# Kernel tuning notes

Measured on AMD Instinct MI355X. Metric: run time of the kernel, lower is better.

Reference implementation:

```python
"""Hybrid bidirectional encoder layer: Hymba-style parallel head groups (short gated convolution + grouped-query attention with QK-norm and 2-D axial rotary) sharing one input and one output projection, followed by a PEER product-key expert-retrieval channel mixer. 16 learned meta tokens are prepended to every sequence and dropped from the output.

Inputs:  x_prompt (BATCH, SEQ, D_MODEL), x_sample (DEC_BATCH, DEC_SEQ, D_MODEL), weights (leading DEPTH axis).
Outputs: (y_prompt (BATCH, SEQ, D_MODEL), y_sample (DEC_BATCH, DEC_SEQ, D_MODEL)).
"""
import jax, jax.numpy as jnp
from jax import lax

D_MODEL = 1024
BATCH = 16
SEQ = 2048
DEPTH = 1
DEC_BATCH = 8
DEC_SEQ = 2048

N_META = 16
GRID_W = 64
CONV_WIDTH = 512
CONV_GROUPS = 8
CONV_KERNEL = 3
N_HEADS = 8
N_KV_HEADS = 2
Q_PER_KV = N_HEADS // N_KV_HEADS
HEAD_DIM = 64
AXIS_DIM = HEAD_DIM // 2
ROPE_THETA = 10000.0
Q_BLOCK = 128
ATTN_WIDTH = N_HEADS * HEAD_DIM
KV_WIDTH = N_KV_HEADS * HEAD_DIM
MIX_WIDTH = CONV_WIDTH + ATTN_WIDTH
IN_WIDTH = 3 * CONV_WIDTH + ATTN_WIDTH + 2 * KV_WIDTH
IN_SPLITS = [CONV_WIDTH, 2 * CONV_WIDTH, 3 * CONV_WIDTH,
             3 * CONV_WIDTH + ATTN_WIDTH, 3 * CONV_WIDTH + ATTN_WIDTH + KV_WIDTH]
PEER_HEADS = 8
PEER_NKEYS = 128
PEER_EXPERTS = PEER_NKEYS * PEER_NKEYS
PEER_QDIM = 256
PEER_HALF = PEER_QDIM // 2
PEER_TOPK = 16
PEER_CHUNK = 256
EPS = 1e-6


def rmsnorm(x, g):
    x32 = x.astype(jnp.float32)
    y = x32 * lax.rsqrt(jnp.mean(x32 * x32, axis=-1, keepdims=True) + EPS)
    return (y * g.astype(jnp.float32)).astype(x.dtype)


def group_rmsnorm(x, g, n_groups):
    shp = x.shape
    x32 = x.astype(jnp.float32).reshape(shp[:-1] + (n_groups, shp[-1] // n_groups))
    y = x32 * lax.rsqrt(jnp.mean(x32 * x32, axis=-1, keepdims=True) + EPS)
    return (y.reshape(shp) * g.astype(jnp.float32)).astype(x.dtype)


def axial_rope_tables(n_tokens):
    rows = n_tokens // GRID_W
    row_ids = jnp.repeat(jnp.arange(rows, dtype=jnp.int32), GRID_W)
    col_ids = jnp.tile(jnp.arange(GRID_W, dtype=jnp.int32), rows)
    meta = jnp.zeros((N_META,), jnp.int32)
    row = jnp.concatenate([meta, row_ids]).astype(jnp.float32)
    col = jnp.concatenate([meta, col_ids]).astype(jnp.float32)
    freqs = ROPE_THETA ** (-jnp.arange(0, AXIS_DIM, 2, dtype=jnp.float32) / AXIS_DIM)
    ang_r = row[:, None] * freqs[None, :]
    ang_c = col[:, None] * freqs[None, :]
    return (jnp.cos(ang_r), jnp.sin(ang_r), jnp.cos(ang_c), jnp.sin(ang_c))


def _rotate(x, cos, sin):
    half = x.shape[-1] // 2
    x1, x2 = x[..., :half], x[..., half:]
    cos = cos[None, :, None, :]
    sin = sin[None, :, None, :]
    return jnp.concatenate([x1 * cos - x2 * sin, x2 * cos + x1 * sin], axis=-1)


def apply_axial_rope(x, tables):
    cos_r, sin_r, cos_c, sin_c = tables
    x32 = x.astype(jnp.float32)
    out = jnp.concatenate([_rotate(x32[..., :AXIS_DIM], cos_r, sin_r),
                           _rotate(x32[..., AXIS_DIM:], cos_c, sin_c)], axis=-1)
    return out.astype(x.dtype)


def attend_block(qb, k, v):
    s = jnp.einsum('bqgrd,bkgd->bgrqk', qb, k, preferred_element_type=jnp.float32) * (HEAD_DIM ** -0.5)
    p = jax.nn.softmax(s, axis=-1).astype(v.dtype)
    return jnp.einsum('bgrqk,bkgd->bqgrd', p, v)


def gqa_attention(q, k, v):
    Bx, L = q.shape[0], q.shape[1]
    n = L - N_META
    out_meta = attend_block(q[:, :N_META], k, v)
    q_real = q[:, N_META:].reshape(Bx, n // Q_BLOCK, Q_BLOCK, N_KV_HEADS, Q_PER_KV, HEAD_DIM)
    q_real = jnp.moveaxis(q_real, 1, 0)
    out_real = lax.map(lambda qb: attend_block(qb, k, v), q_real)
    out_real = jnp.moveaxis(out_real, 0, 1).reshape(Bx, n, N_KV_HEADS, Q_PER_KV, HEAD_DIM)
    return jnp.concatenate([out_meta, out_real], axis=1)


def depthwise_conv3(u, w):
    up = jnp.pad(u, ((0, 0), (1, 1), (0, 0)))
    return up[:, :-2] * w[0] + up[:, 1:-1] * w[1] + up[:, 2:] * w[2]


def peer_ffn(x, wq, subkeys, u_tab, v_tab):
    Bx, L, D = x.shape
    T = Bx * L
    xf = x.reshape(T, D)
    q = (xf @ wq).reshape(T, PEER_HEADS, 2, PEER_HALF)
    s = jnp.einsum('thpc,hpnc->thpn', q, subkeys, preferred_element_type=jnp.float32)
    sv, si = lax.top_k(s, PEER_TOPK)
    cand = (sv[..., 0, :, None] + sv[..., 1, None, :]).reshape(T, PEER_HEADS, PEER_TOPK * PEER_TOPK)
    cand_idx = (si[..., 0, :, None] * PEER_NKEYS + si[..., 1, None, :]).reshape(T, PEER_HEADS, PEER_TOPK * PEER_TOPK)
    cv, cp = lax.top_k(cand, PEER_TOPK)
    eidx = jnp.take_along_axis(cand_idx, cp, axis=-1)
    gates = jax.nn.softmax(cv, axis=-1).astype(x.dtype)
    pad = (-T) % PEER_CHUNK
    nc = (T + pad) // PEER_CHUNK
    xp = jnp.pad(xf, ((0, pad), (0, 0))).reshape(nc, PEER_CHUNK, D)
    ip = jnp.pad(eidx, ((0, pad), (0, 0), (0, 0))).reshape(nc, PEER_CHUNK, PEER_HEADS, PEER_TOPK)
    gp = jnp.pad(gates, ((0, pad), (0, 0), (0, 0))).reshape(nc, PEER_CHUNK, PEER_HEADS, PEER_TOPK)

    def chunk(args):
        xc, ic, gc = args
        uc = jnp.take(u_tab, ic, axis=0)
        a = jax.nn.gelu(jnp.einsum('thkd,td->thk', uc, xc), approximate=False) * gc
        vc = jnp.take(v_tab, ic, axis=0)
        return jnp.einsum('thk,thkd->td', a, vc)

    out = lax.map(chunk, (xp, ip, gp))
    return out.reshape(nc * PEER_CHUNK, D)[:T].reshape(Bx, L, D)


def layer(h, tables, norm_mix_g, w_in, conv_w, q_norm_g, k_norm_g, conv_out_g, attn_out_g,
          w_out, norm_ffn_g, peer_wq, peer_subkeys, peer_u, peer_v):
    Bx, L, _ = h.shape
    xn = rmsnorm(h, norm_mix_g)
    z = xn @ w_in
    gate_b, gate_c, hc, q, k, v = jnp.split(z, IN_SPLITS, axis=-1)
    y_conv = gate_b * depthwise_conv3(gate_c * hc, conv_w)
    y_conv = group_rmsnorm(y_conv, conv_out_g, CONV_GROUPS)
    q = rmsnorm(q.reshape(Bx, L, N_HEADS, HEAD_DIM), q_norm_g)
    k = rmsnorm(k.reshape(Bx, L, N_KV_HEADS, HEAD_DIM), k_norm_g)
    q = apply_axial_rope(q, tables).reshape(Bx, L, N_KV_HEADS, Q_PER_KV, HEAD_DIM)
    k = apply_axial_rope(k, tables)
    v = v.reshape(Bx, L, N_KV_HEADS, HEAD_DIM)
    y_attn = gqa_attention(q, k, v).reshape(Bx, L, ATTN_WIDTH)
    y_attn = group_rmsnorm(y_attn, attn_out_g, N_HEADS)
    h = h + jnp.concatenate([y_conv, y_attn], axis=-1) @ w_out
    h = h + peer_ffn(rmsnorm(h, norm_ffn_g), peer_wq, peer_subkeys, peer_u, peer_v)
    return h


def encode(x, meta_tokens, norm_mix_g, w_in, conv_w, q_norm_g, k_norm_g, conv_out_g, attn_out_g,
           w_out, norm_ffn_g, peer_wq, peer_subkeys, peer_u, peer_v):
    Bx, n, _ = x.shape
    meta = jnp.broadcast_to(meta_tokens.astype(x.dtype)[None], (Bx, N_META, D_MODEL))
    h = jnp.concatenate([meta, x], axis=1)
    tables = axial_rope_tables(n)
    for l in range(DEPTH):
        h = layer(h, tables, norm_mix_g[l], w_in[l], conv_w[l], q_norm_g[l], k_norm_g[l],
                  conv_out_g[l], attn_out_g[l], w_out[l], norm_ffn_g[l], peer_wq[l],
                  peer_subkeys[l], peer_u[l], peer_v[l])
    return h[:, N_META:]


def setup_inputs(seed: int = 0) -> dict:
    key = jax.random.key(seed)
    ks = jax.random.split(key, 16)
    nrm = jax.random.normal
    f32 = jnp.float32
    return {
        'x_prompt': nrm(ks[0], (BATCH, SEQ, D_MODEL), f32),
        'x_sample': nrm(ks[1], (DEC_BATCH, DEC_SEQ, D_MODEL), f32),
        'meta_tokens': nrm(ks[2], (N_META, D_MODEL), f32),
        'norm_mix_g': 1.0 + 0.05 * nrm(ks[3], (DEPTH, D_MODEL), f32),
        'w_in': nrm(ks[4], (DEPTH, D_MODEL, IN_WIDTH), f32) * D_MODEL ** -0.5,
        'conv_w': nrm(ks[5], (DEPTH, CONV_KERNEL, CONV_WIDTH), f32) * CONV_KERNEL ** -0.5,
        'q_norm_g': 1.0 + 0.05 * nrm(ks[6], (DEPTH, HEAD_DIM), f32),
        'k_norm_g': 1.0 + 0.05 * nrm(ks[7], (DEPTH, HEAD_DIM), f32),
        'conv_out_g': 1.0 + 0.05 * nrm(ks[8], (DEPTH, CONV_WIDTH), f32),
        'attn_out_g': 1.0 + 0.05 * nrm(ks[9], (DEPTH, ATTN_WIDTH), f32),
        'w_out': nrm(ks[10], (DEPTH, MIX_WIDTH, D_MODEL), f32) * MIX_WIDTH ** -0.5,
        'norm_ffn_g': 1.0 + 0.05 * nrm(ks[11], (DEPTH, D_MODEL), f32),
        'peer_wq': nrm(ks[12], (DEPTH, D_MODEL, PEER_HEADS * PEER_QDIM), f32) * D_MODEL ** -0.5,
        'peer_subkeys': nrm(ks[13], (DEPTH, PEER_HEADS, 2, PEER_NKEYS, PEER_HALF), f32) * PEER_HALF ** -0.5,
        'peer_u': nrm(ks[14], (DEPTH, PEER_EXPERTS, D_MODEL), f32) * D_MODEL ** -0.5,
        'peer_v': nrm(ks[15], (DEPTH, PEER_EXPERTS, D_MODEL), f32) * 0.25,
    }


def reference(x_prompt, x_sample, meta_tokens, norm_mix_g, w_in, conv_w, q_norm_g, k_norm_g,
              conv_out_g, attn_out_g, w_out, norm_ffn_g, peer_wq, peer_subkeys, peer_u, peer_v):
    y_prompt = encode(x_prompt, meta_tokens, norm_mix_g, w_in, conv_w, q_norm_g, k_norm_g,
                      conv_out_g, attn_out_g, w_out, norm_ffn_g, peer_wq, peer_subkeys, peer_u, peer_v)
    y_sample = encode(x_sample, meta_tokens, norm_mix_g, w_in, conv_w, q_norm_g, k_norm_g,
                      conv_out_g, attn_out_g, w_out, norm_ffn_g, peer_wq, peer_subkeys, peer_u, peer_v)
    return (y_prompt, y_sample)
```

## Files before the change

### kernel.hip

```cpp
#include <hip/hip_runtime.h>
#include <hip/hip_cooperative_groups.h>
#include <cstdint>
#include <cstdio>
namespace cg = cooperative_groups;

#ifndef MK_N_LAUNCHES
#define MK_N_LAUNCHES 1
#endif

typedef unsigned short bf16_t;
typedef short bf16x8 __attribute__((ext_vector_type(8)));
typedef float f32x4 __attribute__((ext_vector_type(4)));
typedef unsigned u32x4 __attribute__((ext_vector_type(4)));
typedef unsigned u32x2 __attribute__((ext_vector_type(2)));
#define LAS __attribute__((address_space(3)))

constexpr int NB = 24, NBP = 16, SEQ = 2048, DM = 1024, NTOK = NB * SEQ;
constexpr int NMETA = 16, INW = 2304, KROWS = 2112;
constexpr int NKEYS = SEQ + NMETA;
constexpr int PQ = 2048;
constexpr float EPS = 1e-6f;
constexpr float C2 = 0.125f * 1.4426950408889634f;
constexpr int NWAVES = 8, NTHR = 512;
constexpr int LDS_BYTES = 163840;
constexpr int NPHASE = 11;

constexpr size_t MiB = 1u << 20;
constexpr size_t WS_CTL = 0;
constexpr size_t WS_WIN = 1 * MiB;
constexpr size_t WS_WOUT = 6 * MiB;
constexpr size_t WS_WQ = 8 * MiB;
constexpr size_t WS_SUBK = 12 * MiB;
constexpr size_t WS_ZMETA = 12 * MiB + 512 * 1024;
constexpr size_t WS_ROPE = WS_ZMETA + 256 * 1024;
constexpr size_t WS_UT = 13 * MiB;
constexpr size_t WS_USC = 29 * MiB, WS_VSC = WS_USC + 64 * 1024;
constexpr size_t WS_SS = WS_USC + 256 * 1024;
constexpr size_t SLICE4 = (size_t)16384 * 128;
constexpr size_t WS_XA = 32 * MiB;
constexpr size_t WS_EI = WS_XA, WS_GT = WS_XA + 12 * MiB;
constexpr size_t WS_Z = 128 * MiB;
constexpr size_t WS_HB = WS_Z;
constexpr size_t WS_QP = WS_Z + 96 * MiB;
constexpr size_t WS_PB = WS_QP;
constexpr size_t WS_AB = WS_PB + (size_t)4 * 49152 * 128 * 4;
constexpr size_t WS_Q = 416 * MiB;
constexpr size_t WS_X8 = WS_Q;
constexpr size_t WS_KB = 464 * MiB;
constexpr size_t WS_VB = 477 * MiB;
constexpr size_t WS_END = 490 * MiB;
constexpr float X8SCALE = 8.0f;
constexpr float WQSCALE = 64.0f;
constexpr float A8SCALE = 256.0f;

struct Args {
    const float* xp; const float* xs; const float* meta; const float* g_mix; const float* w_in; const float* conv_w;
    const float* qg; const float* kg; const float* conv_g; const float* attn_g; const float* w_out; const float* g_ffn;
    const float* wq; const float* subk; const float* pu; const float* pv;
    float* out; unsigned char* ws; int ph_lo, ph_hi;
};

__device__ __forceinline__ unsigned f2bf(float f) { unsigned u = __builtin_bit_cast(unsigned, f); return (u + 0x7fffu + ((u >> 16) & 1u)) >> 16; }
typedef float f32x2_pk __attribute__((ext_vector_type(2))); typedef __bf16 bf16x2_pk __attribute__((ext_vector_type(2)));
__device__ __forceinline__ unsigned pk2(float lo, float hi) { const f32x2_pk v = {lo, hi}; const bf16x2_pk b = __builtin_convertvector(v, bf16x2_pk); return __builtin_bit_cast(unsigned, b); }
__device__ __forceinline__ float bflo(unsigned w) { return __builtin_bit_cast(float, w << 16); }
__device__ __forceinline__ float bfhi(unsigned w) { return __builtin_bit_cast(float, w & 0xffff0000u); }
__device__ __forceinline__ float bf2f(bf16_t h) { return __builtin_bit_cast(float, (unsigned)h << 16); }
__device__ __forceinline__ void unpack8(u32x4 w, float* f) {
    f[0] = bflo(w.x); f[1] = bfhi(w.x); f[2] = bflo(w.y); f[3] = bfhi(w.y); f[4] = bflo(w.z); f[5] = bfhi(w.z); f[6] = bflo(w.w); f[7] = bfhi(w.w);
}
__device__ __forceinline__ u32x4 pack8(const float* f) { u32x4 w; w.x = pk2(f[0], f[1]); w.y = pk2(f[2], f[3]); w.z = pk2(f[4], f[5]); w.w = pk2(f[6], f[7]); return w; }
__device__ __forceinline__ float wave_sum(float v) {
#pragma unroll
    for (int o = 1; o < 64; o <<= 1) v += __shfl_xor(v, o);
    return v;
}
__device__ __forceinline__ float wave_max(float v) {
#pragma unroll
    for (int o = 1; o < 64; o <<= 1) v = fmaxf(v, __shfl_xor(v, o));
    return v;
}
__device__ __forceinline__ const float* xrow_ptr(const Args& a, int r) { return r < NBP * SEQ ? a.xp + (size_t)r * DM : a.xs + (size_t)(r - NBP * SEQ) * DM; }

__device__ __forceinline__ int permin(int n  ) {
    if (n >= 512 && n < 1536) { const int hc = (n - 512) >> 9, c = (n - 512) & 511; return 512 + (c >> 7) * 256 + hc * 128 + (c & 127); }
    if (n >= 1536 && n < 2048) { const int c = n - 1536, hh = c >> 6, half = (c >> 5) & 1; return 1536 + 256 * (hh >> 2) + 128 * half + 32 * (hh & 3) + (c & 31); }
    if (n >= 2048) { const int c = n - 2048, s = c >> 6, half = (c >> 5) & 1; return 2048 + 128 * half + 32 * s + (c & 31); }
    return n; }
__device__ __forceinline__ void p0_transpose_item(const float* W, int K, int N, bf16_t* WT, float* scr, int item, int lane, const float* gk = nullptr  , bool dperm = false) {
    const int nblk = N / 32, kb = item / nblk, nb = item % nblk, k0 = 64 * kb, n0 = 32 * nb, nd0 = dperm ? permin(n0) : n0;
#pragma unroll 8
    for (int i = 0; i < 32; ++i) { const int kk = 2 * i + (lane >> 5); scr[kk * 33 + (lane & 31)] = W[(size_t)(k0 + kk) * N + n0 + (lane & 31)] * (gk ? gk[k0 + kk] : 1.0f); }
    asm volatile("s_waitcnt lgkmcnt(0)" ::: "memory");
    const int c = lane & 7;
#pragma unroll
    for (int j = 0; j < 4; ++j) { const int n = (lane >> 3) + 8 * j; const float* s = scr + (8 * c) * 33 + n;
        u32x4 o; o.x = pk2(s[0 * 33], s[1 * 33]); o.y = pk2(s[2 * 33], s[3 * 33]); o.z = pk2(s[4 * 33], s[5 * 33]); o.w = pk2(s[6 * 33], s[7 * 33]);
        *(u32x4*)(WT + (size_t)(nd0 + n) * K + k0 + 8 * c) = o; }
    asm volatile("s_waitcnt lgkmcnt(0)" ::: "memory");
}
__device__ __forceinline__ void p0_transpose_item_fp8(const float* W, int K, int N, unsigned char* WT, float* scr, int item, int lane, const float* gk, float wscale) {
    const int nblk = N / 32, kb = item / nblk, nb = item % nblk, k0 = 64 * kb, n0 = 32 * nb;
#pragma unroll 8
    for (int i = 0; i < 32; ++i) { const int kk = 2 * i + (lane >> 5); scr[kk * 33 + (lane & 31)] = W[(size_t)(k0 + kk) * N + n0 + (lane & 31)] * (gk[k0 + kk] * wscale); }
    asm volatile("s_waitcnt lgkmcnt(0)" ::: "memory");
    const int c = lane & 7;
#pragma unroll
    for (int j = 0; j < 4; ++j) { const int n = (lane >> 3) + 8 * j; const float* s = scr + (8 * c) * 33 + n;
        unsigned w0 = (unsigned)__builtin_amdgcn_cvt_pk_fp8_f32(s[0 * 33], s[1 * 33], 0, false); w0 = (unsigned)__builtin_amdgcn_cvt_pk_fp8_f32(s[2 * 33], s[3 * 33], (int)w0, true);
        unsigned w1 = (unsigned)__builtin_amdgcn_cvt_pk_fp8_f32(s[4 * 33], s[5 * 33], 0, false); w1 = (unsigned)__builtin_amdgcn_cvt_pk_fp8_f32(s[6 * 33], s[7 * 33], (int)w1, true);
        *(u32x2*)(WT + (size_t)(n0 + n) * K + k0 + 8 * c) = (u32x2){w0, w1}; }
    asm volatile("s_waitcnt lgkmcnt(0)" ::: "memory");
}
__device__ __forceinline__ void cast_region(const float* src, bf16_t* dst, size_t n, size_t gtid, size_t nthreads) {
    for (size_t i = gtid * 8; i < n; i += nthreads * 8) {
        const f32x4 a = *(const f32x4*)(src + i), b = *(const f32x4*)(src + i + 4);
        u32x4 o; o.x = pk2(a.x, a.y); o.y = pk2(a.z, a.w); o.z = pk2(b.x, b.y); o.w = pk2(b.z, b.w);
        *(u32x4*)(dst + i) = o;
    }
}
template <bool PERM64> __device__ __forceinline__ void table_fp4(const float* src, unsigned char* dst, float* scale, const float* gcol  , int gw, int NGW, int lane) {
    f32x4 v[4], vn[4], g[4];
#pragma unroll
    for (int j = 0; j < 4; ++j) g[j] = gcol ? *(const f32x4*)(gcol + lane * 16 + 4 * j) : (f32x4){1.f, 1.f, 1.f, 1.f};
    if (gw < 16384) {
#pragma unroll
        for (int j = 0; j < 4; ++j) v[j] = __builtin_nontemporal_load((const f32x4*)(src + (size_t)gw * DM + lane * 16 + 4 * j)); }
    for (int row = gw; row < 16384; row += NGW) {
        { const int rn = row + NGW < 16384 ? row + NGW : row;
#pragma unroll
          for (int j = 0; j < 4; ++j) vn[j] = __builtin_nontemporal_load((const f32x4*)(src + (size_t)rn * DM + lane * 16 + 4 * j)); }
        float m = 0.f;
#pragma unroll
        for (int j = 0; j < 4; ++j) { v[j] = v[j] * g[j]; m = fmaxf(fmaxf(m, fmaxf(fabsf(v[j].x), fabsf(v[j].y))), fmaxf(fabsf(v[j].z), fabsf(v[j].w))); }
        m = wave_max(m);
        const float s = fmaxf(m, 1e-30f) * (1.0f / 6.0f), inv = 1.0f / s;
        unsigned char* rowp = dst + (size_t)(lane >> 4) * SLICE4 + (size_t)row * 128;
        if (!PERM64) {
            unsigned w0 = 0u, w1 = 0u;
            w0 = __builtin_amdgcn_cvt_scalef32_pk_fp4_f32(w0, v[0].x * inv, v[0].y * inv, 1.0f, 0); w0 = __builtin_amdgcn_cvt_scalef32_pk_fp4_f32(w0, v[0].z * inv, v[0].w * inv, 1.0f, 1);
            w0 = __builtin_amdgcn_cvt_scalef32_pk_fp4_f32(w0, v[1].x * inv, v[1].y * inv, 1.0f, 2); w0 = __builtin_amdgcn_cvt_scalef32_pk_fp4_f32(w0, v[1].z * inv, v[1].w * inv, 1.0f, 3);
            w1 = __builtin_amdgcn_cvt_scalef32_pk_fp4_f32(w1, v[2].x * inv, v[2].y * inv, 1.0f, 0); w1 = __builtin_amdgcn_cvt_scalef32_pk_fp4_f32(w1, v[2].z * inv, v[2].w * inv, 1.0f, 1);
            w1 = __builtin_amdgcn_cvt_scalef32_pk_fp4_f32(w1, v[3].x * inv, v[3].y * inv, 1.0f, 2); w1 = __builtin_amdgcn_cvt_scalef32_pk_fp4_f32(w1, v[3].z * inv, v[3].w * inv, 1.0f, 3);
            *(u32x2*)(rowp + (lane & 15) * 8) = (u32x2){w0, w1};
        } else {
            unsigned char* gp = rowp + ((lane & 15) >> 2) * 32 + (lane & 3) * 2;
#pragma unroll
            for (int m = 0; m < 4; ++m) { unsigned wm = 0u;
                wm = __builtin_amdgcn_cvt_scalef32_pk_fp4_f32(wm, v[0][m] * inv, v[1][m] * inv, 1.0f, 0); wm = __builtin_amdgcn_cvt_scalef32_pk_fp4_f32(wm, v[2][m] * inv, v[3][m] * inv, 1.0f, 1);
                *(unsigned short*)(gp + 8 * m) = (unsigned short)wm; }
        }
        if (lane == 0) scale[row] = s;
#pragma unroll
        for (int j = 0; j < 4; ++j) v[j] = vn[j];
    }
}
__device__ __forceinline__ void p0_prologue(const Args& a, unsigned char* lds, int tid, int lane, int wave) {
    const int G = gridDim.x, gw = blockIdx.x * NWAVES + wave, NGW = G * NWAVES;
    float* ldsf = (float*)lds;
    if (blockIdx.x < INW / 64) {
        float* xm = ldsf;
        float* red = ldsf + 16 * 1024;
#pragma unroll
        for (int rr = 0; rr < 2; ++rr) { const int r = 2 * wave + rr; f32x4 v[4]; float ss = 0.f;
#pragma unroll
            for (int j = 0; j < 4; ++j) { v[j] = *(const f32x4*)(a.meta + (size_t)r * DM + (lane + 64 * j) * 4); ss += v[j].x * v[j].x + v[j].y * v[j].y + v[j].z * v[j].z + v[j].w * v[j].w; }
            const float rstd = 1.0f / sqrtf(wave_sum(ss) * (1.0f / DM) + EPS);
#pragma unroll
            for (int j = 0; j < 4; ++j) { const int c = (lane + 64 * j) * 4; const f32x4 g = *(const f32x4*)(a.g_mix + c); *(f32x4*)(xm + r * 1024 + c) = v[j] * rstd * g; }
        }
        __syncthreads();
        const int n0 = blockIdx.x * 64, k0 = wave * 128;
        float acc[16];
#pragma unroll
        for (int r = 0; r < 16; ++r) acc[r] = 0.f;
        for (int kb = k0; kb < k0 + 128; kb += 16) { float wv[16];
#pragma unroll
            for (int q = 0; q < 16; ++q) wv[q] = a.w_in[(size_t)(kb + q) * INW + n0 + lane];
#pragma unroll
            for (int q = 0; q < 16; ++q)
#pragma unroll
                for (int r = 0; r < 16; ++r) acc[r] += xm[r * 1024 + kb + q] * wv[q]; }
#pragma unroll
        for (int r = 0; r < 16; ++r) red[(wave * 16 + r) * 64 + lane] = acc[r];
        __syncthreads();
        float* zmeta = (float*)(a.ws + WS_ZMETA);
        for (int o = tid; o < 1024; o += NTHR) { const int r = o >> 6, c = o & 63; float s = 0.f;
#pragma unroll
            for (int w = 0; w < 8; ++w) s += red[(w * 16 + r) * 64 + c];
            zmeta[r * INW + n0 + c] = s; }
        __syncthreads();
    }
    if (blockIdx.x == INW / 64) {
        float* rope = (float*)(a.ws + WS_ROPE);
        for (int i = tid; i < 64 * 16; i += NTHR) { const int pos = i >> 4, f = i & 15;
            const float freq = exp2f(-(float)f * (13.287712379549449f / 16.0f)); const float rev = (float)pos * freq * 0.15915494309189535f; const float fr = rev - floorf(rev);
            rope[2 * i] = __builtin_amdgcn_cosf(fr); rope[2 * i + 1] = __builtin_amdgcn_sinf(fr); }
    }
    if ((int)blockIdx.x > INW / 64 || G <= INW / 64 + 1) {
        float* scr = ldsf + wave * (64 * 33);
        constexpr int I_IN = (DM / 64) * (INW / 32), I_OUT = (DM / 64) * (DM / 32), I_WQ = (DM / 64) * (PQ / 32);
        const int first = (G <= INW / 64 + 1) ? 0 : INW / 64 + 1, nw = (G - first) * NWAVES;
        for (int it = ((int)blockIdx.x - first) * NWAVES + wave; it < I_IN + I_OUT + I_WQ; it += nw) {
            int r = it;
            if (r < I_IN) { p0_transpose_item(a.w_in, DM, INW, (bf16_t*)(a.ws + WS_WIN), scr, r, lane, nullptr, true); continue; } r -= I_IN;
            if (r < I_OUT) { p0_transpose_item(a.w_out, DM, DM, (bf16_t*)(a.ws + WS_WOUT), scr, r, lane); continue; } r -= I_OUT;
            p0_transpose_item_fp8(a.wq, DM, PQ, a.ws + WS_WQ, scr, r, lane, a.g_ffn, WQSCALE);
        }
    }
    {
        const size_t gtid = (size_t)blockIdx.x * NTHR + tid, nth = (size_t)G * NTHR;
        cast_region(a.subk, (bf16_t*)(a.ws + WS_SUBK), (size_t)16 * 128 * 128, gtid, nth);
        for (size_t i = gtid; i < (size_t)NTOK; i += nth) ((float*)(a.ws + WS_SS))[i] = 0.f;
    }
    {
        bf16_t* XA = (bf16_t*)(a.ws + WS_XA);
        f32x4 g[4], v[4], vn[4];
#pragma unroll
        for (int j = 0; j < 4; ++j) g[j] = *(const f32x4*)(a.g_mix + (lane + 64 * j) * 4);
        if (gw < NTOK) { const float* xr = xrow_ptr(a, gw);
#pragma unroll
            for (int j = 0; j < 4; ++j) v[j] = __builtin_nontemporal_load((const f32x4*)(xr + (lane + 64 * j) * 4)); }
        for (int r = gw; r < NTOK; r += NGW) {
            { const float* xn = xrow_ptr(a, r + NGW < NTOK ? r + NGW : r);
#pragma unroll
              for (int j = 0; j < 4; ++j) vn[j] = __builtin_nontemporal_load((const f32x4*)(xn + (lane + 64 * j) * 4)); }
            float ss = 0.f;
#pragma unroll
            for (int j = 0; j < 4; ++j) ss += v[j].x * v[j].x + v[j].y * v[j].y + v[j].z * v[j].z + v[j].w * v[j].w;
            const float rstd = 1.0f / sqrtf(wave_sum(ss) * (1.0f / DM) + EPS);
#pragma unroll
            for (int j = 0; j < 4; ++j) { const int c = (lane + 64 * j) * 4; const f32x4 o = v[j] * rstd * g[j];
                u32x2 w; w.x = pk2(o.x, o.y); w.y = pk2(o.z, o.w); *(u32x2*)(XA + (size_t)r * DM + c) = w; }
#pragma unroll
            for (int j = 0; j < 4; ++j) v[j] = vn[j];
        }
    }
}

constexpr int ZW = 1024;
struct P2In { u32x4 w[4]; };
__device__ __forceinline__ void p2_load(P2In& in, const bf16_t* ZB, int r, int lane) {
    const int t = r & 2047, c0 = lane * 8; const bf16_t* zr = ZB + (size_t)r * ZW;
    const bf16_t* zp = (t > 0) ? zr - ZW : zr; const bf16_t* zn = (t < SEQ - 1) ? zr + ZW : zr;
    in.w[0] = *(const u32x4*)(zr + c0); in.w[1] = *(const u32x4*)(zr + 512 + c0); in.w[2] = *(const u32x4*)(zp + 512 + c0); in.w[3] = *(const u32x4*)(zn + 512 + c0);
}
__device__ __forceinline__ void p2_pass(const Args& a, int lane, int gw, int NGW) {
    const bf16_t* ZB = (const bf16_t*)(a.ws + WS_Z); const float* zmeta = (const float*)(a.ws + WS_ZMETA);
    bf16_t* XA = (bf16_t*)(a.ws + WS_XA);
    const int c0 = lane * 8;
    float cw0[8], cw1[8], cw2[8], cgn[8];
#pragma unroll
    for (int j = 0; j < 8; ++j) { cw0[j] = a.conv_w[c0 + j]; cw1[j] = a.conv_w[512 + c0 + j]; cw2[j] = a.conv_w[1024 + c0 + j]; cgn[j] = a.conv_g[c0 + j]; }
    P2In cur, nxt, nx2;
    if (gw < NTOK) { p2_load(cur, ZB, gw, lane); p2_load(nxt, ZB, gw + NGW < NTOK ? gw + NGW : gw, lane); }
    for (int it = gw; it < NTOK; it += NGW) {
        {
            const int r = it, t = r & 2047;
            { const int rn = it + 2 * NGW < NTOK ? it + 2 * NGW : it; p2_load(nx2, ZB, rn, lane); }
            float gb[8], uc[8], up[8], un[8];
            unpack8(cur.w[0], gb); unpack8(cur.w[1], uc); unpack8(cur.w[2], up);
            if (t == 0) {
#pragma unroll
                for (int j = 0; j < 8; ++j) up[j] = zmeta[15 * INW + 512 + c0 + j] * zmeta[15 * INW + 1024 + c0 + j]; }
            unpack8(cur.w[3], un);
#pragma unroll
            for (int j = 0; j < 8; ++j) un[j] = (t < SEQ - 1) ? un[j] : 0.f;
            float y[8], ss = 0.f;
#pragma unroll
            for (int j = 0; j < 8; ++j) { y[j] = gb[j] * (up[j] * cw0[j] + uc[j] * cw1[j] + un[j] * cw2[j]); ss += y[j] * y[j]; }
            ss += __shfl_xor(ss, 1); ss += __shfl_xor(ss, 2); ss += __shfl_xor(ss, 4);
            const float rstd = 1.0f / sqrtf(ss * (1.0f / 64.0f) + EPS);
#pragma unroll
            for (int j = 0; j < 8; ++j) y[j] = y[j] * rstd * cgn[j];
            *(u32x4*)(XA + (size_t)r * DM + c0) = pack8(y);
            cur = nxt; nxt = nx2;
        }
    }
}
__device__ __forceinline__ void kv_meta_rows(const Args& a, int lane, int gw, int NGW) {
    const float* zmeta = (const float*)(a.ws + WS_ZMETA); bf16_t* KB = (bf16_t*)(a.ws + WS_KB); bf16_t* VB = (bf16_t*)(a.ws + WS_VB);
    const int i = lane & 7;
    for (int it = NTOK + gw; it < NTOK + NB * 64; it += NGW) {
        {
            const int it2 = it - NTOK, b = it2 >> 6, j64 = it2 & 63; const int l16 = lane & 15, g = l16 >> 3;
            float k[8], v[8];
            if (j64 < NMETA) {
                const float* zm = zmeta + j64 * INW; float ss = 0.f;
#pragma unroll
                for (int j = 0; j < 8; ++j) { k[j] = zm[2048 + l16 * 8 + j]; v[j] = zm[2176 + l16 * 8 + j]; ss += k[j] * k[j]; }
                ss += __shfl_xor(ss, 1); ss += __shfl_xor(ss, 2); ss += __shfl_xor(ss, 4);
                const float rstd = 1.0f / sqrtf(ss * (1.0f / 64.0f) + EPS);
#pragma unroll
                for (int j = 0; j < 8; ++j) k[j] = k[j] * rstd * a.kg[i * 8 + j];
            } else {
#pragma unroll
                for (int j = 0; j < 8; ++j) { k[j] = 0.f; v[j] = 0.f; }
            }
            const size_t krow = ((size_t)(b * 2 + g) * KROWS + SEQ + j64) * 64 + i * 8;
            if (lane < 16) *(u32x4*)(KB + krow) = pack8(k);
            else if (lane < 32) *(u32x4*)(VB + krow) = pack8(v);
        }
    }
}

typedef float f32x16 __attribute__((ext_vector_type(16)));
__device__ __forceinline__ void ce_desc(float& a, float& b) { float h, l; asm("v_max_f32_e32 %0, %1, %2" : "=v"(h) : "v"(a), "v"(b)); asm("v_min_f32_e32 %0, %1, %2" : "=v"(l) : "v"(a), "v"(b)); a = h; b = l; }
__device__ __forceinline__ float vmaxf(float a, float b) { float h; asm("v_max_f32_e32 %0, %1, %2" : "=v"(h) : "v"(a), "v"(b)); return h; }
template <int N> __device__ __forceinline__ void bitonic_sort_desc(float* v) {
#pragma unroll
    for (int k = 2; k <= N; k <<= 1)
#pragma unroll
        for (int j = k >> 1; j > 0; j >>= 1)
#pragma unroll
            for (int i = 0; i < N; ++i) { const int l = i ^ j; if (l > i) { if ((i & k) == 0) ce_desc(v[i], v[l]); else ce_desc(v[l], v[i]); } }
}
__device__ __forceinline__ void sort16_desc(float* v) {
    ce_desc(v[0], v[13]); ce_desc(v[1], v[12]); ce_desc(v[2], v[15]); ce_desc(v[3], v[14]); ce_desc(v[4], v[8]); ce_desc(v[5], v[6]); ce_desc(v[7], v[11]); ce_desc(v[9], v[10]);
    ce_desc(v[0], v[5]); ce_desc(v[1], v[7]); ce_desc(v[2], v[9]); ce_desc(v[3], v[4]); ce_desc(v[6], v[13]); ce_desc(v[8], v[14]); ce_desc(v[10], v[15]); ce_desc(v[11], v[12]);
    ce_desc(v[0], v[1]); ce_desc(v[2], v[3]); ce_desc(v[4], v[5]); ce_desc(v[6], v[8]); ce_desc(v[7], v[9]); ce_desc(v[10], v[11]); ce_desc(v[12], v[13]); ce_desc(v[14], v[15]);
    ce_desc(v[0], v[2]); ce_desc(v[1], v[3]); ce_desc(v[4], v[10]); ce_desc(v[5], v[11]); ce_desc(v[6], v[7]); ce_desc(v[8], v[9]); ce_desc(v[12], v[14]); ce_desc(v[13], v[15]);
    ce_desc(v[1], v[2]); ce_desc(v[3], v[12]); ce_desc(v[4], v[6]); ce_desc(v[5], v[7]); ce_desc(v[8], v[10]); ce_desc(v[9], v[11]); ce_desc(v[13], v[14]);
    ce_desc(v[1], v[4]); ce_desc(v[2], v[6]); ce_desc(v[5], v[8]); ce_desc(v[7], v[10]); ce_desc(v[9], v[13]); ce_desc(v[11], v[14]);
    ce_desc(v[2], v[4]); ce_desc(v[3], v[6]); ce_desc(v[9], v[12]); ce_desc(v[11], v[13]);
    ce_desc(v[3], v[5]); ce_desc(v[6], v[8]); ce_desc(v[7], v[9]); ce_desc(v[10], v[12]);
    ce_desc(v[3], v[4]); ce_desc(v[5], v[6]); ce_desc(v[7], v[8]); ce_desc(v[9], v[10]); ce_desc(v[11], v[12]);
    ce_desc(v[6], v[7]); ce_desc(v[8], v[9]);
}
template <int N> __device__ __forceinline__ void bitonic_merge_desc(float* v) {
#pragma unroll
    for (int j = N >> 1; j > 0; j >>= 1)
#pragma unroll
        for (int i = 0; i < N; ++i) { const int l = i ^ j; if (l > i) ce_desc(v[i], v[l]); }
}
__device__ __forceinline__ float vmed3f(float a, float b, float c) { float m; asm("v_med3_f32 %0, %1, %2, %3" : "=v"(m) : "v"(a), "v"(b), "v"(c)); return m; }
__device__ __forceinline__ void merge_top16(float* x, const float* y) {
#pragma unroll
    for (int i = 0; i < 8; ++i) { const float a = x[i], b = x[i + 8], c = y[7 - i], d = y[15 - i]; x[i] = vmaxf(a, c); x[i + 8] = vmed3f(a, c, vmaxf(b, d)); }
#pragma unroll
    for (int j = 4; j > 0; j >>= 1)
#pragma unroll
        for (int i = 0; i < 16; ++i) { const int l = i ^ j; if (l > i) ce_desc(x[i], x[l]); }
}
__device__ __forceinline__ void merge_top16_ce(float* x, const float* y) {
#pragma unroll
    for (int i = 0; i < 16; ++i) x[i] = vmaxf(x[i], y[15 - i]);
    bitonic_merge_desc<16>(x);
}
__device__ __forceinline__ void insert16(float* t, float x) {
#pragma unroll
    for (int k = 0; k < 16; ++k) ce_desc(t[k], x);
}
constexpr int SK_ROW = 272, SK_MAT = 128 * SK_ROW;
__device__ __forceinline__ void p7_half(const bf16_t* qrow  , const LAS unsigned char* skl  , int hi4, float* T) {
    f32x16 acc[4];
#pragma unroll
    for (int nb = 0; nb < 4; ++nb)
#pragma unroll
        for (int r = 0; r < 16; ++r) acc[nb][r] = 0.f;
    bf16x8 bq[8];
#pragma unroll
    for (int ks = 0; ks < 8; ++ks) bq[ks] = *(const bf16x8*)(qrow + ks * 16);
#pragma unroll
    for (int ks = 0; ks < 8; ++ks) {
#pragma unroll
        for (int nb = 0; nb < 4; ++nb) { const bf16x8 ak = *(const LAS bf16x8*)(skl + nb * 32 * SK_ROW + ks * 32); acc[nb] = __builtin_amdgcn_mfma_f32_32x32x16_bf16(ak, bq[ks], acc[nb], 0, 0, 0); }
        if (ks & 1) __builtin_amdgcn_sched_barrier(0);
    }
    float L[16];
#pragma unroll
    for (int nb = 0; nb < 4; ++nb) {
        float v[16];
#pragma unroll
        for (int r = 0; r < 16; ++r) { const float sc = acc[nb][r]; v[r] = __uint_as_float((__float_as_uint(sc) & ~127u) | (unsigned)(nb * 32 + (r & 3) + 8 * (r >> 2))); }
        sort16_desc(v);
        if (nb == 0) {
#pragma unroll
            for (int r = 0; r < 16; ++r) L[r] = v[r];
        } else merge_top16(L, v);
    }
#pragma unroll
    for (int r = 0; r < 16; ++r) { const unsigned w = __builtin_bit_cast(unsigned, L[r]); T[r] = __builtin_bit_cast(float, w | (unsigned)hi4); }
}
__device__ __forceinline__ unsigned pick_byte(unsigned p0, unsigned p1, unsigned p2, unsigned p3, unsigned i) {
    const unsigned sel = (i & 7u) | 0x0c0c0c00u;
    const unsigned lo = __builtin_amdgcn_perm(p1, p0, sel), hi = __builtin_amdgcn_perm(p3, p2, sel);
    return (i & 8u) ? hi : lo;
}
__device__ __forceinline__ void p7_topk(const Args& a, unsigned char* lds, int tid, int lane, int wave) {
    const bf16_t* QP = (const bf16_t*)(a.ws + WS_QP); const bf16_t* SUBK = (const bf16_t*)(a.ws + WS_SUBK);
    unsigned short* EIDX = (unsigned short*)(a.ws + WS_EI); bf16_t* GATE = (bf16_t*)(a.ws + WS_GT); const float* SSQ = (const float*)(a.ws + WS_SS);
    const int r32 = lane & 31, hi = lane >> 5;
    const int hp = blockIdx.x & 3, grp = blockIdx.x >> 2, ngrp = gridDim.x >> 2;
    { const u32x4* src = (const u32x4*)(SUBK + (size_t)hp * 4 * 128 * 128);
      for (int i = tid; i < 4 * 128 * 16; i += NTHR) { const int row = i >> 4, ch = i & 15; *(LAS u32x4*)((LAS unsigned char*)lds + row * SK_ROW + ch * 16) = src[i]; } }
    __syncthreads();
    const LAS unsigned char* skl = (const LAS unsigned char*)lds + r32 * SK_ROW + 16 * hi;
    for (int blk = grp * NWAVES + wave; blk < NTOK / 32; blk += ngrp * NWAVES) {
        const int tok = blk * 32 + r32;
        const float rs_l2e = 1.4426950408889634f / sqrtf(SSQ[tok] * (1.0f / DM) + EPS);
        float M0[16], M1[16];
        {
            float B0[16], B1[16];
            p7_half(QP + (size_t)tok * PQ + (2 * hp) * 256 + 8 * hi, skl + 0 * SK_MAT, 4 * hi, M0);
            p7_half(QP + (size_t)tok * PQ + (2 * hp) * 256 + 128 + 8 * hi, skl + 1 * SK_MAT, 4 * hi, M1);
            p7_half(QP + (size_t)tok * PQ + (2 * hp + 1) * 256 + 8 * hi, skl + 2 * SK_MAT, 4 * hi, B0);
            p7_half(QP + (size_t)tok * PQ + (2 * hp + 1) * 256 + 128 + 8 * hi, skl + 3 * SK_MAT, 4 * hi, B1);
#pragma unroll
            for (int i = 0; i < 16; ++i) {
                const auto r0 = __builtin_amdgcn_permlane32_swap(__builtin_bit_cast(unsigned, M0[i]), __builtin_bit_cast(unsigned, B0[i]), false, false);
                const unsigned a0 = r0[0], b0 = r0[1]; M0[i] = __builtin_bit_cast(float, a0); B0[i] = __builtin_bit_cast(float, b0);
                const auto r1 = __builtin_amdgcn_permlane32_swap(__builtin_bit_cast(unsigned, M1[i]), __builtin_bit_cast(unsigned, B1[i]), false, false);
                const unsigned a1 = r1[0], b1 = r1[1]; M1[i] = __builtin_bit_cast(float, a1); B1[i] = __builtin_bit_cast(float, b1); }
            merge_top16(M0, B0); merge_top16(M1, B1);
        }
        const int h = 2 * hp + hi;
#define CAND(i, j) __builtin_bit_cast(float, (__builtin_bit_cast(unsigned, M0[i] + M1[j]) & ~255u) | (unsigned)((i) * 16 + (j)))
        float tc[16], l2[16], l3[16];
#pragma unroll
        for (int j = 0; j < 16; ++j) tc[j] = CAND(0, j);
#pragma unroll
        for (int j = 0; j < 8; ++j) { l2[j] = CAND(1, j); l2[8 + j] = CAND(15 - j, 0); }
        bitonic_merge_desc<16>(l2);
        merge_top16_ce(tc, l2);
        l3[0] = CAND(2, 0); l3[1] = CAND(2, 1); l3[2] = CAND(2, 2); l3[3] = CAND(2, 3); l3[4] = CAND(2, 4); l3[5] = CAND(3, 0); l3[6] = CAND(3, 1); l3[7] = CAND(3, 2); l3[8] = CAND(3, 3);
        l3[9] = CAND(4, 0); l3[10] = CAND(4, 1); l3[11] = CAND(4, 2); l3[12] = CAND(5, 0); l3[13] = CAND(5, 1); l3[14] = CAND(6, 0); l3[15] = CAND(6, 1);
        sort16_desc(l3);
        merge_top16_ce(tc, l3);
        insert16(tc, CAND(7, 0)); insert16(tc, CAND(7, 1));
#undef CAND
#define PK4(M, q) ((__builtin_bit_cast(unsigned, M[4 * (q)]) & 127u) | ((__builtin_bit_cast(unsigned, M[4 * (q) + 1]) & 127u) << 8) | ((__builtin_bit_cast(unsigned, M[4 * (q) + 2]) & 127u) << 16) | ((__builtin_bit_cast(unsigned, M[4 * (q) + 3]) & 127u) << 24))
        const unsigned a0 = PK4(M0, 0), a1 = PK4(M0, 1), a2 = PK4(M0, 2), a3 = PK4(M0, 3), b0 = PK4(M1, 0), b1 = PK4(M1, 1), b2 = PK4(M1, 2), b3 = PK4(M1, 3);
#undef PK4
        float e[16], sum = 0.f;
#pragma unroll
        for (int k = 0; k < 16; ++k) { e[k] = exp2f((tc[k] - tc[0]) * rs_l2e); sum += e[k]; }
        const float inv = 1.0f / sum;
        int eo[16];
#pragma unroll
        for (int k = 0; k < 16; ++k) { const unsigned code = __builtin_bit_cast(unsigned, tc[k]) & 255u; eo[k] = (int)(pick_byte(a0, a1, a2, a3, code >> 4) * 128u + pick_byte(b0, b1, b2, b3, code & 15u)); e[k] *= inv; }
        unsigned short* ep = EIDX + ((size_t)tok * 8 + h) * 16; bf16_t* gp = GATE + ((size_t)tok * 8 + h) * 16;
#pragma unroll
        for (int k = 0; k < 16; k += 8) { u32x4 pk; pk.x = (unsigned)eo[k] | ((unsigned)eo[k + 1] << 16); pk.y = (unsigned)eo[k + 2] | ((unsigned)eo[k + 3] << 16); pk.z = (unsigned)eo[k + 4] | ((unsigned)eo[k + 5] << 16); pk.w = (unsigned)eo[k + 6] | ((unsigned)eo[k + 7] << 16); *(u32x4*)(ep + k) = pk; }
#pragma unroll
        for (int k = 0; k < 16; k += 8) *(u32x4*)(gp + k) = (u32x4){pk2(e[k], e[k + 1]), pk2(e[k + 2], e[k + 3]), pk2(e[k + 4], e[k + 5]), pk2(e[k + 6], e[k + 7])};
    }
}

typedef _Float16 h2_t __attribute__((ext_vector_type(2)));
typedef float f32x2 __attribute__((ext_vector_type(2)));
__device__ __forceinline__ float dot32_fp4(u32x4 w, const h2_t* xh) {
    float acc = 0.f;
#pragma unroll
    for (int d = 0; d < 4; ++d) {
        const unsigned wd = w[d];
        acc = __builtin_amdgcn_fdot2(__builtin_amdgcn_cvt_scalef32_pk_f16_fp4(wd, 1.0f, 0), xh[4 * d], acc, false);
        acc = __builtin_amdgcn_fdot2(__builtin_amdgcn_cvt_scalef32_pk_f16_fp4(wd, 1.0f, 1), xh[4 * d + 1], acc, false);
        acc = __builtin_amdgcn_fdot2(__builtin_amdgcn_cvt_scalef32_pk_f16_fp4(wd, 1.0f, 2), xh[4 * d + 2], acc, false);
        acc = __builtin_amdgcn_fdot2(__builtin_amdgcn_cvt_scalef32_pk_f16_fp4(wd, 1.0f, 3), xh[4 * d + 3], acc, false);
    }
    return acc;
}
typedef int i32x4 __attribute__((ext_vector_type(4)));
struct PMeta { unsigned p[8]; };
#define GAS __attribute__((address_space(1)))
template <class T> __device__ __forceinline__ GAS T* sgpr_ptr(T* p) { asm volatile("" : "+s"(p)); return (GAS T*)p; }
__device__ __forceinline__ void pm_load(PMeta& m, const unsigned short* EIDX, int t  , int seg) {
    const GAS unsigned char* rb = sgpr_ptr((const unsigned char*)(EIDX + (size_t)t * 128)); const unsigned lo = (unsigned)seg * 32u;
#pragma unroll
    for (int q = 0; q < 2; ++q) { const u32x4 ev = __builtin_nontemporal_load((const GAS u32x4*)(rb + (lo + q * 16u))); m.p[4 * q] = ev.x; m.p[4 * q + 1] = ev.y; m.p[4 * q + 2] = ev.z; m.p[4 * q + 3] = ev.w; }
}
#define SCHED_FENCE() __builtin_amdgcn_sched_barrier(0)
__device__ __forceinline__ void rows16_load(u32x4 (&w)[16], const unsigned char* Tbase, unsigned lane_off, const PMeta& m) {
#pragma unroll
    for (int j = 0; j < 16; ++j) { const unsigned pw = m.p[j >> 1]; const unsigned e = (j & 1) ? (pw >> 16) : (pw & 0xffffu); w[j] = *(const u32x4*)(Tbase + (e * 128u + lane_off)); }
}
#define PEER_GEOM() const int s4 = blockIdx.x & 3, th = (blockIdx.x >> 2) & 1, wq = (blockIdx.x >> 3) * NWAVES + wave, NWQ = (gridDim.x >> 3) * NWAVES, t_beg = th * (NTOK / 2) + wq, t_end = (th + 1) * (NTOK / 2)
#define TCL(t) ((t) < t_end ? (t) : t_end - 1)
typedef int v8i_t __attribute__((ext_vector_type(8)));
struct UTok { u32x4 A[8][2]; u32x4 B[2][2]; };
__device__ __forceinline__ void u_issue(UTok& T, const unsigned char* Ts  , const unsigned char* x8row  , unsigned idlo, unsigned idhi, int lane) {
    const int r16 = lane >> 2; const unsigned c16 = (unsigned)(lane & 3) * 16u; const unsigned q16 = (unsigned)(lane >> 4) * 16u;
#pragma unroll
    for (int h = 0; h < 8; ++h) { const unsigned e = (unsigned)__shfl((int)(h < 4 ? idlo : idhi), (h & 3) * 16 + r16);
#pragma unroll
        for (int ks = 0; ks < 2; ++ks) T.A[h][ks] = *(const u32x4*)(Ts + (e * 128u + 64u * ks + c16)); }
#pragma unroll
    for (int ks = 0; ks < 2; ++ks)
#pragma unroll
        for (int hf = 0; hf < 2; ++hf) T.B[ks][hf] = __builtin_nontemporal_load((const GAS u32x4*)(sgpr_ptr(x8row) + (128u * ks + 64u * hf + q16)));
}
__device__ __forceinline__ void u_compute(const UTok& T, int lane, bf16_t* dst  ) {
    f32x4 acc[8];
#pragma unroll
    for (int h = 0; h < 8; ++h) {
        acc[h] = (f32x4){0.f, 0.f, 0.f, 0.f};
#pragma unroll
        for (int ks = 0; ks < 2; ++ks) {
            const int src = (4 * (lane & 15) + (lane >> 4)) * 4;
            const v8i_t av = {__builtin_amdgcn_ds_bpermute(src, (int)T.A[h][ks].x), __builtin_amdgcn_ds_bpermute(src, (int)T.A[h][ks].y), __builtin_amdgcn_ds_bpermute(src, (int)T.A[h][ks].z), __builtin_amdgcn_ds_bpermute(src, (int)T.A[h][ks].w), 0, 0, 0, 0};
            const v8i_t bv = {(int)T.B[ks][0].x, (int)T.B[ks][0].y, (int)T.B[ks][0].z, (int)T.B[ks][0].w, (int)T.B[ks][1].x, (int)T.B[ks][1].y, (int)T.B[ks][1].z, (int)T.B[ks][1].w};
            acc[h] = __builtin_amdgcn_mfma_scale_f32_16x16x128_f8f6f4(av, bv, acc[h], 4  , 0  , 0, 0x7F7F7F7F, 0, 0x7F7F7F7F);
        }
    }
    const int j16 = lane & 15; f32x4 r = acc[0];
#pragma unroll
    for (int h = 1; h < 8; ++h) r = (j16 == h) ? acc[h] : r;
    if (j16 < 8) __builtin_nontemporal_store((u32x2){pk2(r[0], r[1]), pk2(r[2], r[3])}, (GAS u32x2*)(sgpr_ptr((unsigned char*)dst) + (unsigned)(j16 * 16 + (lane >> 4) * 4) * 2u));
}
__device__ __forceinline__ void p8a_u(const Args& a, int lane, int wave) {
    const unsigned short* EIDX = (const unsigned short*)(a.ws + WS_EI); bf16_t* PB = (bf16_t*)(a.ws + WS_PB);
    PEER_GEOM();
    const unsigned char* Ts = a.ws + WS_UT + (size_t)s4 * SLICE4; const unsigned char* x8 = a.ws + WS_X8 + s4 * 256;
    bf16_t* pb = PB + (size_t)s4 * NTOK * 128;
#define IDLOAD(lo, hi, t) do { const GAS unsigned short* ip_ = sgpr_ptr(EIDX + (size_t)(t) * 128); lo = ip_[lane]; hi = ip_[64 + lane]; } while (0)
    UTok TA, TB; unsigned ia0, ia1, ib0, ib1;
    IDLOAD(ia0, ia1, TCL(t_beg)); IDLOAD(ib0, ib1, TCL(t_beg + NWQ));
    u_issue(TA, Ts, x8 + (size_t)TCL(t_beg) * DM, ia0, ia1, lane);
    IDLOAD(ia0, ia1, TCL(t_beg + 2 * NWQ));
    for (int t = t_beg; t < t_end; t += 2 * NWQ) {
        SCHED_FENCE();
        u_issue(TB, Ts, x8 + (size_t)TCL(t + NWQ) * DM, ib0, ib1, lane); IDLOAD(ib0, ib1, TCL(t + 3 * NWQ));
        SCHED_FENCE();
        u_compute(TA, lane, pb + (size_t)t * 128);
        SCHED_FENCE();
        u_issue(TA, Ts, x8 + (size_t)TCL(t + 2 * NWQ) * DM, ia0, ia1, lane); IDLOAD(ia0, ia1, TCL(t + 4 * NWQ));
        SCHED_FENCE();
        if (t + NWQ < t_end) u_compute(TB, lane, pb + (size_t)(t + NWQ) * 128);
    }
#undef IDLOAD
}
__device__ __forceinline__ void p8c_combine(const Args& a, unsigned char* lds, int tid) {
    const u32x2* PB = (const u32x2*)(a.ws + WS_PB); unsigned* AB = (unsigned*)(a.ws + WS_AB); const u32x2* GATE = (const u32x2*)(a.ws + WS_GT); const float* SS = (const float*)(a.ws + WS_SS);
    const unsigned short* EIDX = (const unsigned short*)(a.ws + WS_EI); const float* su = (const float*)(a.ws + WS_USC); const float* sv = (const float*)(a.ws + WS_VSC);
    const size_t n4 = (size_t)NTOK * 128 / 4, nth = (size_t)gridDim.x * NTHR;
    LAS float* su_l = (LAS float*)lds; LAS float* sv_l = su_l + 16384;
    for (int i = tid; i < 16384 / 4; i += NTHR) { *(LAS f32x4*)(su_l + 4 * i) = *(const f32x4*)(su + 4 * i); *(LAS f32x4*)(sv_l + 4 * i) = *(const f32x4*)(sv + 4 * i); }
    __syncthreads();
    float calib;
    { unsigned a1 = 0u; a1 = __builtin_amdgcn_cvt_scalef32_pk_fp4_f32(a1, 1.0f, 1.0f, 1.0f, 0); a1 = __builtin_amdgcn_cvt_scalef32_pk_fp4_f32(a1, 1.0f, 1.0f, 1.0f, 1);
      a1 = __builtin_amdgcn_cvt_scalef32_pk_fp4_f32(a1, 1.0f, 1.0f, 1.0f, 2); a1 = __builtin_amdgcn_cvt_scalef32_pk_fp4_f32(a1, 1.0f, 1.0f, 1.0f, 3);
      unsigned b1 = (unsigned)__builtin_amdgcn_cvt_pk_fp8_f32(1.0f, 1.0f, 0, false); b1 = (unsigned)__builtin_amdgcn_cvt_pk_fp8_f32(1.0f, 1.0f, (int)b1, true);
      const v8i_t av = {(int)a1, (int)a1, (int)a1, (int)a1, 0, 0, 0, 0}, bv = {(int)b1, (int)b1, (int)b1, (int)b1, (int)b1, (int)b1, (int)b1, (int)b1};
      const f32x4 c = __builtin_amdgcn_mfma_scale_f32_16x16x128_f8f6f4(av, bv, (f32x4){0.f, 0.f, 0.f, 0.f}, 4, 0, 0, 0x7F7F7F7F, 0, 0x7F7F7F7F);
      calib = 128.0f / c[0] * (1.0f / X8SCALE); }
    for (size_t i = (size_t)blockIdx.x * NTHR + tid; i < n4; i += nth) {
        f32x4 d = {0.f, 0.f, 0.f, 0.f};
#pragma unroll
        for (int s2 = 0; s2 < 4; ++s2) { const u32x2 p = __builtin_nontemporal_load(PB + (size_t)s2 * n4 + i); d += (f32x4){bflo(p.x), bfhi(p.x), bflo(p.y), bfhi(p.y)}; }
        const u32x2 gw2 = __builtin_nontemporal_load(GATE + i); const f32x4 g = {bflo(gw2.x), bfhi(gw2.x), bflo(gw2.y), bfhi(gw2.y)}; const u32x2 ew = __builtin_nontemporal_load((const u32x2*)EIDX + i);
        const unsigned e[4] = {ew.x & 0xffffu, ew.x >> 16, ew.y & 0xffffu, ew.y >> 16}; float o[4];
        const float cr = calib / sqrtf(SS[i >> 5] * (1.0f / DM) + EPS);
#pragma unroll
        for (int j = 0; j < 4; ++j) { const float z = d[j] * su_l[e[j]] * cr; o[j] = 0.5f * z * (1.0f + erff(z * 0.70710678118654752f)) * g[j] * sv_l[e[j]]; }
        unsigned w8 = (unsigned)__builtin_amdgcn_cvt_pk_fp8_f32(o[0] * A8SCALE, o[1] * A8SCALE, 0, false); w8 = (unsigned)__builtin_amdgcn_cvt_pk_fp8_f32(o[2] * A8SCALE, o[3] * A8SCALE, (int)w8, true); AB[i] = w8;
    }
}
typedef int v2i_t __attribute__((ext_vector_type(2)));
constexpr int VROW = 144, VIMG = 128 * VROW;
struct VRec { u32x4 a8[2]; u32x2 h; };
__device__ __forceinline__ void v_token(const u32x4 (&w)[16], const VRec& rc, LAS unsigned char* vl  , float oscale, int lane, float* dst  , bool do_store) {
    const int seg = lane >> 3, c8 = lane & 7, i16 = lane & 15, q = lane >> 4;
#pragma unroll
    for (int j = 0; j < 16; ++j) *(LAS u32x4*)(vl + (seg * 16 + j) * VROW + c8 * 16) = w[j];
    asm volatile("s_waitcnt lgkmcnt(0)" ::: "memory");
    const v8i_t av = {(int)rc.a8[0].x, (int)rc.a8[0].y, (int)rc.a8[0].z, (int)rc.a8[0].w, (int)rc.a8[1].x, (int)rc.a8[1].y, (int)rc.a8[1].z, (int)rc.a8[1].w};
    const LAS unsigned char* rp = vl + (32 * q + i16) * VROW;
    float val[4] = {0.f, 0.f, 0.f, 0.f};
#pragma unroll
    for (int cb = 0; cb < 16; ++cb) {
        const v2i_t r1 = __builtin_amdgcn_ds_read_tr4_b64_v2i32((LAS v2i_t*)(rp + cb * 8)), r2 = __builtin_amdgcn_ds_read_tr4_b64_v2i32((LAS v2i_t*)(rp + 16 * VROW + cb * 8));
        const v8i_t bv = {r1.x, r1.y, r2.x, r2.y, 0, 0, 0, 0};
        const f32x4 acc = __builtin_amdgcn_mfma_scale_f32_16x16x128_f8f6f4(av, bv, (f32x4){0.f, 0.f, 0.f, 0.f}, 0  , 4  , 0, 0x7F7F7F7F, 0, 0x7F7F7F7F);
        const float a0 = acc[0]; val[cb & 3] = (q == (cb >> 2)) ? a0 : val[cb & 3];
    }
    asm volatile("s_waitcnt lgkmcnt(0)" ::: "memory");
    if (do_store) {
        *(GAS f32x4*)(sgpr_ptr((unsigned char*)dst) + (unsigned)lane * 16u) = (f32x4){bflo(rc.h.x) + val[0] * oscale, bfhi(rc.h.x) + val[1] * oscale, bflo(rc.h.y) + val[2] * oscale, bfhi(rc.h.y) + val[3] * oscale};
    } else asm volatile("" :: "v"(val[0]), "v"(val[1]), "v"(val[2]), "v"(val[3]));
}
__device__ __forceinline__ void p8b_v(const Args& a, unsigned char* lds, int lane, int wave, bool do_store) {
    const unsigned short* EIDX = (const unsigned short*)(a.ws + WS_EI); const unsigned char* AB = a.ws + WS_AB; const bf16_t* HB = (const bf16_t*)(a.ws + WS_HB);
    PEER_GEOM();
    const int seg = lane >> 3, c8 = lane & 7, q = lane >> 4;
    const unsigned char* Ts = a.ws + WS_UT + (size_t)(4 + s4) * SLICE4; const unsigned loff = c8 * 16;
    LAS unsigned char* vl = (LAS unsigned char*)lds + wave * VIMG;
    float oscale;
    { unsigned a1 = 0u; a1 = __builtin_amdgcn_cvt_scalef32_pk_fp4_f32(a1, 1.0f, 1.0f, 1.0f, 0); a1 = __builtin_amdgcn_cvt_scalef32_pk_fp4_f32(a1, 1.0f, 1.0f, 1.0f, 1);
      a1 = __builtin_amdgcn_cvt_scalef32_pk_fp4_f32(a1, 1.0f, 1.0f, 1.0f, 2); a1 = __builtin_amdgcn_cvt_scalef32_pk_fp4_f32(a1, 1.0f, 1.0f, 1.0f, 3);
      unsigned b1 = (unsigned)__builtin_amdgcn_cvt_pk_fp8_f32(1.0f, 1.0f, 0, false); b1 = (unsigned)__builtin_amdgcn_cvt_pk_fp8_f32(1.0f, 1.0f, (int)b1, true);
      const v8i_t av = {(int)b1, (int)b1, (int)b1, (int)b1, (int)b1, (int)b1, (int)b1, (int)b1}, bv = {(int)a1, (int)a1, (int)a1, (int)a1, 0, 0, 0, 0};
      const f32x4 c = __builtin_amdgcn_mfma_scale_f32_16x16x128_f8f6f4(av, bv, (f32x4){0.f, 0.f, 0.f, 0.f}, 0, 4, 0, 0x7F7F7F7F, 0, 0x7F7F7F7F);
      oscale = 128.0f / c[0] * (1.0f / A8SCALE); }
    const unsigned aoff = (unsigned)q * 16u, hoff = (unsigned)(s4 * 256 + 4 * lane) * 2u;
#define REC_LOAD(R, t) do { const GAS unsigned char* ab_ = sgpr_ptr(AB + (size_t)(t) * 128); R.a8[0] = __builtin_nontemporal_load((const GAS u32x4*)(ab_ + aoff)); R.a8[1] = __builtin_nontemporal_load((const GAS u32x4*)(ab_ + (64u + aoff))); \
        R.h = __builtin_nontemporal_load((const GAS u32x2*)(sgpr_ptr((const unsigned char*)(HB + (size_t)(t) * DM)) + hoff)); } while (0)
    PMeta mA, mB; u32x4 wA[16], wB[16]; VRec rA, rB;
    pm_load(mA, EIDX, TCL(t_beg), seg); pm_load(mB, EIDX, TCL(t_beg + NWQ), seg);
    rows16_load(wA, Ts, loff, mA); REC_LOAD(rA, TCL(t_beg));
    pm_load(mA, EIDX, TCL(t_beg + 2 * NWQ), seg);
    for (int t = t_beg; t < t_end; t += 2 * NWQ) {
        SCHED_FENCE();
        rows16_load(wB, Ts, loff, mB); REC_LOAD(rB, TCL(t + NWQ)); pm_load(mB, EIDX, TCL(t + 3 * NWQ), seg);
        SCHED_FENCE();
        v_token(wA, rA, vl, oscale, lane, a.out + (size_t)t * DM + s4 * 256, do_store);
        SCHED_FENCE();
        rows16_load(wA, Ts, loff, mA); REC_LOAD(rA, TCL(t + 2 * NWQ)); pm_load(mA, EIDX, TCL(t + 4 * NWQ), seg);
        SCHED_FENCE();
        if (t + NWQ < t_end) v_token(wB, rB, vl, oscale, lane, a.out + (size_t)(t + NWQ) * DM + s4 * 256, do_store);
    }
#undef REC_LOAD
#undef TCL
#undef PEER_GEOM
}

namespace pg8 {
#define PG8_LAS __attribute__((address_space(3)))
typedef unsigned short bf16_t;
typedef short bf16x8 __attribute__((ext_vector_type(8)));
typedef float f32x4 __attribute__((ext_vector_type(4)));
typedef unsigned u32x4 __attribute__((ext_vector_type(4)));
typedef int v4i_t __attribute__((ext_vector_type(4))); typedef int v8i_t __attribute__((ext_vector_type(8)));
constexpr int BM = 256, BK = 64, HALF = 128, HTB = HALF * BK * 2  , STAGE_BYTES = 8 * HTB, NXCD = 8, WGM = 8;

__host__ __device__ __forceinline__ int lds_byte(int r, int c) { const int st = (r >> 4) * 2 + (c >> 5), rr = r & 15, cc = c & 31, ob = rr * 64 + cc * 2; return st * 1024 + (ob ^ (((ob >> 9) & 1) << 5)); }
__host__ __device__ __forceinline__ void stage_rc(int b, int& R, int& C) { const int st = b / 1024, sb = b % 1024, swz = sb ^ (((sb >> 9) & 1) << 5); R = (st >> 1) * 16 + swz / 64; C = (st & 1) * 32 + (swz % 64) / 2; }
__host__ __device__ __forceinline__ int perm32(int rho) { const int n = rho >> 4, i = rho & 15; return 8 * (i >> 2) + 4 * n + (i & 3); }

struct Unit { int pm, pn; };
struct Gemm { const bf16_t* A; const bf16_t* Bt; int M, N, K; };

struct StaticOrder {
    int nM, nN, nwg, G, c;
    __host__ __device__ void init(int M, int N, int G_, int c_) { nM = M / BM; nN = N / BM; nwg = nM * nN; G = G_; c = c_; }
    __host__ __device__ bool next(int i, Unit& u) const {
        const long L = (long)i * G + c; if (L >= nwg) return false;
        int wgid = (int)L; { const int q = nwg / NXCD, r = nwg % NXCD, xcd = wgid % NXCD, off = wgid / NXCD; wgid = (xcd < r ? xcd * (q + 1) : r * (q + 1) + (xcd - r) * q) + off; }
        const int nig = WGM * nN, gid = wgid / nig, fm = gid * WGM, gsz = (nM - fm) < WGM ? (nM - fm) : WGM;
        u.pm = fm + ((wgid % nig) % gsz); u.pn = (wgid % nig) / gsz; return true;
    }
    __device__ __forceinline__ void a_ready(const Unit&) const {}
    __device__ __forceinline__ void done(const Unit&) const {}
};


__device__ __forceinline__ unsigned cvt_pk_bf16(float lo, float hi) { unsigned r; asm volatile("v_cvt_pk_bf16_f32 %0, %1, %2" : "=v"(r) : "v"(lo), "v"(hi)); return r; }
struct EpiInProj {
    static constexpr bool PERM = true, AFTER_DRAIN = false;
    bf16_t* O; bf16_t* QB; bf16_t* KB; bf16_t* VB; const float* rope; const float* qg; const float* kg;
    template <bool NORM> __device__ __forceinline__ void head_row(f32x4 a00, f32x4 a01, f32x4 a10, f32x4 a11, const float* g0, const float* g1, int t, int fq, bf16_t* dst  ) const {
        float x0[8] = {a00[0], a00[1], a00[2], a00[3], a01[0], a01[1], a01[2], a01[3]}, x1[8] = {a10[0], a10[1], a10[2], a10[3], a11[0], a11[1], a11[2], a11[3]};
        if (NORM) {
            float ss = 0.f;
#pragma unroll
            for (int e = 0; e < 8; ++e) ss += x0[e] * x0[e] + x1[e] * x1[e];
            ss += __shfl_xor(ss, 16); ss += __shfl_xor(ss, 32);
            const float rstd = 1.0f / sqrtf(ss * (1.0f / 64.0f) + 1e-6f);
            const float* r0 = rope + (((t >> 6) * 16 + (fq & 1) * 8) * 2); const float* r1 = rope + (((t & 63) * 16 + (fq & 1) * 8) * 2);
            f32x4 c0[4], c1[4];
#pragma unroll
            for (int q4 = 0; q4 < 4; ++q4) { c0[q4] = *(const f32x4*)(r0 + 4 * q4); c1[q4] = *(const f32x4*)(r1 + 4 * q4); }
#pragma unroll
            for (int e = 0; e < 8; ++e) { x0[e] *= rstd * g0[e]; x1[e] *= rstd * g1[e]; }
#pragma unroll
            for (int e = 0; e < 8; ++e) { const float o0 = __shfl_xor(x0[e], 32), o1 = __shfl_xor(x1[e], 32);
                const float cs0 = c0[e >> 1][(e & 1) * 2], sn0 = c0[e >> 1][(e & 1) * 2 + 1], cs1 = c1[e >> 1][(e & 1) * 2], sn1 = c1[e >> 1][(e & 1) * 2 + 1];
                x0[e] = (fq & 2) ? x0[e] * cs0 + o0 * sn0 : x0[e] * cs0 - o0 * sn0; x1[e] = (fq & 2) ? x1[e] * cs1 + o1 * sn1 : x1[e] * cs1 - o1 * sn1; }
        }
        u32x4 w; w.x = cvt_pk_bf16(x0[0], x0[1]); w.y = cvt_pk_bf16(x0[2], x0[3]); w.z = cvt_pk_bf16(x0[4], x0[5]); w.w = cvt_pk_bf16(x0[6], x0[7]); *(u32x4*)dst = w;
        w.x = cvt_pk_bf16(x1[0], x1[1]); w.y = cvt_pk_bf16(x1[2], x1[3]); w.z = cvt_pk_bf16(x1[4], x1[5]); w.w = cvt_pk_bf16(x1[6], x1[7]); *(u32x4*)(dst + 32) = w;
    }
    __device__ __forceinline__ void operator()(const f32x4 (&acc)[2][2][4][2], const Unit& u, int wr, int wc, int fr, int fq) const {
        const int row0 = u.pm * BM + wr * 64 + fr, pn = u.pn;
        if (pn < 2) {
            const int col0 = 256 * pn + wc * 32 + 8 * fq;
#pragma unroll
            for (int ai = 0; ai < 2; ++ai)
#pragma unroll
                for (int m = 0; m < 4; ++m) { bf16_t* rowp = O + (size_t)(row0 + ai * HALF + m * 16) * 1024 + col0;
#pragma unroll
                    for (int bj = 0; bj < 2; ++bj) { const f32x4 v0 = acc[ai][bj][m][0], v1 = acc[ai][bj][m][1];
                        u32x4 w; w.x = cvt_pk_bf16(v0[0], v0[1]); w.y = cvt_pk_bf16(v0[2], v0[3]); w.z = cvt_pk_bf16(v1[0], v1[1]); w.w = cvt_pk_bf16(v1[2], v1[3]);
                        *(u32x4*)(rowp + bj * HALF) = w; } }
        } else if (pn < 6) {
            const int col0 = 512 + 128 * (pn - 2) + wc * 32 + 8 * fq;
#pragma unroll
            for (int ai = 0; ai < 2; ++ai)
#pragma unroll
                for (int m = 0; m < 4; ++m) { const f32x4 v0 = acc[ai][0][m][0] * acc[ai][1][m][0], v1 = acc[ai][0][m][1] * acc[ai][1][m][1];
                    u32x4 w; w.x = cvt_pk_bf16(v0[0], v0[1]); w.y = cvt_pk_bf16(v0[2], v0[3]); w.z = cvt_pk_bf16(v1[0], v1[1]); w.w = cvt_pk_bf16(v1[2], v1[3]);
                    *(u32x4*)(O + (size_t)(row0 + ai * HALF + m * 16) * 1024 + col0) = w; }
        } else if (pn < 8) {
            float g0[8], g1[8];
#pragma unroll
            for (int e = 0; e < 8; ++e) { g0[e] = qg[8 * fq + e] * C2; g1[e] = qg[32 + 8 * fq + e] * C2; }
            const int hh = 4 * (pn - 6) + wc;
#pragma unroll
            for (int ai = 0; ai < 2; ++ai)
#pragma unroll
                for (int m = 0; m < 4; ++m) { const int r = row0 + ai * HALF + m * 16;
                    head_row<true>(acc[ai][0][m][0], acc[ai][0][m][1], acc[ai][1][m][0], acc[ai][1][m][1], g0, g1, r & 2047, fq, QB + (size_t)r * 512 + hh * 64 + 8 * fq); }
        } else {
            float g0[8], g1[8];
#pragma unroll
            for (int e = 0; e < 8; ++e) { g0[e] = kg[8 * fq + e]; g1[e] = kg[32 + 8 * fq + e]; }
            const int g = wc & 1;
#pragma unroll
            for (int ai = 0; ai < 2; ++ai)
#pragma unroll
                for (int m = 0; m < 4; ++m) { const int r = row0 + ai * HALF + m * 16, b = r >> 11, t = r & 2047; const size_t krow = ((size_t)(b * 2 + g) * KROWS + t) * 64 + 8 * fq;
                    if (wc < 2) head_row<true>(acc[ai][0][m][0], acc[ai][0][m][1], acc[ai][1][m][0], acc[ai][1][m][1], g0, g1, t, fq, KB + krow);
                    else head_row<false>(acc[ai][0][m][0], acc[ai][0][m][1], acc[ai][1][m][0], acc[ai][1][m][1], g0, g1, t, fq, VB + krow); }
        }
    }
};
struct EpiBf16 {
    static constexpr bool PERM = true, AFTER_DRAIN = false;
    bf16_t* O; int ldc; float scale;
    __device__ __forceinline__ void operator()(const f32x4 (&acc)[2][2][4][2], const Unit& u, int wr, int wc, int fr, int fq) const {
        const int row0 = u.pm * BM + wr * 64 + fr; const int col0 = u.pn * BM + wc * 32 + 8 * fq;
#pragma unroll
        for (int ai = 0; ai < 2; ++ai)
#pragma unroll
            for (int m = 0; m < 4; ++m) { bf16_t* rowp = O + (size_t)(row0 + ai * HALF + m * 16) * ldc + col0;
#pragma unroll
                for (int bj = 0; bj < 2; ++bj) { const f32x4 v0 = acc[ai][bj][m][0] * scale, v1 = acc[ai][bj][m][1] * scale;
                    u32x4 w; w.x = cvt_pk_bf16(v0[0], v0[1]); w.y = cvt_pk_bf16(v0[2], v0[3]); w.z = cvt_pk_bf16(v1[0], v1[1]); w.w = cvt_pk_bf16(v1[2], v1[3]);
                    *(u32x4*)(rowp + bj * HALF) = w; } }
    }
};
struct EpiResidNorm {
    static constexpr bool PERM = true, AFTER_DRAIN = false;
    const float* xp; const float* xs; float* out; int split_row; bf16_t* hb; unsigned char* h8; float* ss; float x8scale;
    __device__ __forceinline__ const float* xrow(int r, int col0) const { return (r < split_row ? xp + (size_t)r * 1024 : xs + (size_t)(r - split_row) * 1024) + col0; }
    __device__ __forceinline__ void operator()(const f32x4 (&acc)[2][2][4][2], const Unit& u, int wr, int wc, int fr, int fq) const {
        const int col0 = u.pn * BM + wc * 32 + 8 * fq, rbase = u.pm * BM + wr * 64 + fr;
        f32x4 xv[4][2][2];
#pragma unroll
        for (int m = 0; m < 4; ++m) { const float* xr = xrow(rbase + m * 16, col0);
#pragma unroll
            for (int bj = 0; bj < 2; ++bj) { xv[m][bj][0] = *(const f32x4*)(xr + bj * HALF); xv[m][bj][1] = *(const f32x4*)(xr + bj * HALF + 4); } }
#pragma unroll
        for (int ai = 0; ai < 2; ++ai)
#pragma unroll
            for (int m = 0; m < 4; ++m) { const int r = rbase + ai * HALF + m * 16;
                bf16_t* brow = hb + (size_t)r * 1024 + col0; unsigned char* qrow = h8 + (size_t)r * 1024 + col0; float s = 0.f;
                f32x4 h[2][2];
#pragma unroll
                for (int bj = 0; bj < 2; ++bj) { h[bj][0] = xv[m][bj][0] + acc[ai][bj][m][0]; h[bj][1] = xv[m][bj][1] + acc[ai][bj][m][1]; }
                if (ai == 0) { const float* xr = xrow(r + HALF, col0);
#pragma unroll
                    for (int bj = 0; bj < 2; ++bj) { xv[m][bj][0] = *(const f32x4*)(xr + bj * HALF); xv[m][bj][1] = *(const f32x4*)(xr + bj * HALF + 4); } }
#pragma unroll
                for (int bj = 0; bj < 2; ++bj) { const f32x4 h0 = h[bj][0], h1 = h[bj][1];
                    u32x4 wb; wb.x = cvt_pk_bf16(h0[0], h0[1]); wb.y = cvt_pk_bf16(h0[2], h0[3]); wb.z = cvt_pk_bf16(h1[0], h1[1]); wb.w = cvt_pk_bf16(h1[2], h1[3]); *(u32x4*)(brow + bj * HALF) = wb;
                    unsigned w0 = (unsigned)__builtin_amdgcn_cvt_pk_fp8_f32(h0[0] * x8scale, h0[1] * x8scale, 0, false); w0 = (unsigned)__builtin_amdgcn_cvt_pk_fp8_f32(h0[2] * x8scale, h0[3] * x8scale, (int)w0, true);
                    unsigned w1 = (unsigned)__builtin_amdgcn_cvt_pk_fp8_f32(h1[0] * x8scale, h1[1] * x8scale, 0, false); w1 = (unsigned)__builtin_amdgcn_cvt_pk_fp8_f32(h1[2] * x8scale, h1[3] * x8scale, (int)w1, true);
                    *(u32x2*)(qrow + bj * HALF) = (u32x2){w0, w1};
                    s += ((h0[0] * h0[0] + h0[1] * h0[1]) + (h0[2] * h0[2] + h0[3] * h0[3])) + ((h1[0] * h1[0] + h1[1] * h1[1]) + (h1[2] * h1[2] + h1[3] * h1[3])); }
                s += __shfl_xor(s, 16); s += __shfl_xor(s, 32);
                if (fq == 0) atomicAdd(ss + r, s); }
    }
};
struct EpiResid {
    static constexpr bool PERM = false, AFTER_DRAIN = false;
    const float* xp; const float* xs; float* out; int split_row;
    __device__ __forceinline__ void operator()(const f32x4 (&acc)[2][2][4][2], const Unit& u, int wr, int wc, int fr, int fq) const {
        const int col0 = u.pn * BM + wc * 32 + 4 * fq;
#pragma unroll
        for (int ai = 0; ai < 2; ++ai)
#pragma unroll
            for (int m = 0; m < 4; ++m) { const int r = u.pm * BM + ai * HALF + wr * 64 + m * 16 + fr;
                const float* xr = (r < split_row ? xp + (size_t)r * 1024 : xs + (size_t)(r - split_row) * 1024) + col0; float* orow = out + (size_t)r * 1024 + col0;
#pragma unroll
                for (int bj = 0; bj < 2; ++bj)
#pragma unroll
                    for (int n = 0; n < 2; ++n) { const f32x4 bs = *(const f32x4*)(xr + bj * HALF + n * 16); *(f32x4*)(orow + bj * HALF + n * 16) = bs + acc[ai][bj][m][n]; } }
    }
};

template <class Epi, class Sched, bool ALIGN_EPI = false, bool SP2 = false, bool FP8 = false>
__device__ __forceinline__ void gemm_phase(PG8_LAS unsigned char* lds, const Gemm g, const Sched& S, const Epi& E) {
    const int tid = threadIdx.x, wid = __builtin_amdgcn_readfirstlane(tid >> 6), lane = tid & 63, wr = wid >> 2, wc = wid & 3, fr = lane & 15, fq = lane >> 4;
    const int K = g.K, nt = K / BK;
    unsigned voffA[2], voffB[2];
#pragma unroll
    for (int i = 0; i < 2; ++i) { int R, C; stage_rc(tid * 16 + i * 8192, R, C); const int Rb = Epi::PERM ? ((R & ~31) + perm32(R & 31)) : R;
        voffA[i] = (unsigned)(R * K + C) * 2u; voffB[i] = (unsigned)(Rb * K + C) * 2u; }
    const size_t kstep = (size_t)(BK * 2);
    const size_t hstep = (size_t)HALF * K * 2;
    const size_t tstep = 2 * hstep;
    const unsigned ldsw = (unsigned)wid * 1024u;
    const int aoff = lds_byte(wr * 64 + fr, fq * 8), boff = lds_byte(wc * 32 + fr, fq * 8);
#define PG8_SA(b, h) (((b) * 2 + (h)) * HTB)
#define PG8_SB(b, h) ((4 + (b) * 2 + (h)) * HTB)
#define PG8_STAGE(bufoff, gbase, voff) do { _Pragma("unroll") for (int _i = 0; _i < 2; ++_i) \
        __builtin_amdgcn_global_load_lds((const unsigned*)((const char*)(gbase) + (voff)[_i]), (PG8_LAS unsigned*)(lds + (bufoff) + ldsw + _i * 8192), 16, 0, 0); } while (0)
#define PG8_LDA(dst, b, h) do { if constexpr (FP8) { _Pragma("unroll") for (int m = 0; m < 4; ++m) dst##8[m] = __builtin_shufflevector(*(const PG8_LAS v4i_t*)(lds + PG8_SA(b, h) + aoff + m * 2048), *(const PG8_LAS v4i_t*)(lds + PG8_SA(b, h) + aoff + m * 2048 + 1024), 0, 1, 2, 3, 4, 5, 6, 7); } \
        else { _Pragma("unroll") for (int m = 0; m < 4; ++m) _Pragma("unroll") for (int k = 0; k < 2; ++k) dst[m][k] = *(const PG8_LAS bf16x8*)(lds + PG8_SA(b, h) + aoff + m * 2048 + k * 1024); } } while (0)
#define PG8_LDB(dst, b, h) do { if constexpr (FP8) { _Pragma("unroll") for (int n = 0; n < 2; ++n) dst##8[n] = __builtin_shufflevector(*(const PG8_LAS v4i_t*)(lds + PG8_SB(b, h) + boff + n * 2048), *(const PG8_LAS v4i_t*)(lds + PG8_SB(b, h) + boff + n * 2048 + 1024), 0, 1, 2, 3, 4, 5, 6, 7); } \
        else { _Pragma("unroll") for (int n = 0; n < 2; ++n) _Pragma("unroll") for (int k = 0; k < 2; ++k) dst[n][k] = *(const PG8_LAS bf16x8*)(lds + PG8_SB(b, h) + boff + n * 2048 + k * 1024); } } while (0)
#define PG8_MMA(ai, bj, At, Bt) do { __builtin_amdgcn_s_setprio(1); _Pragma("unroll") for (int m = 0; m < 4; ++m) _Pragma("unroll") for (int n = 0; n < 2; ++n) { \
        if constexpr (FP8) { asm volatile("v_mfma_scale_f32_16x16x128_f8f6f4 %0, %1, %2, %0, %3, %3 op_sel_hi:[0,0,0]" : "+v"(acc[ai][bj][m][n]) : "v"(Bt##8[n]), "v"(At##8[m]), "v"(mfma_one)); } \
        else { _Pragma("unroll") for (int k = 0; k < 2; ++k) acc[ai][bj][m][n] = __builtin_amdgcn_mfma_f32_16x16x32_bf16(Bt[n][k], At[m][k], acc[ai][bj][m][n], 0, 0, 0); } } __builtin_amdgcn_s_setprio(0); } while (0)
#define PG8_WAIT_V(n) asm volatile("s_waitcnt vmcnt(" #n ")" ::: "memory")
#define PG8_WAIT_L(n) asm volatile("s_waitcnt lgkmcnt(" #n ")" ::: "memory")
#define PG8_BAR __builtin_amdgcn_s_barrier()
#define PG8_SCHED __builtin_amdgcn_sched_barrier(0)
    Unit cur, nxt; int ui = 0;
    if (!S.next(0, cur)) return;
    f32x4 acc[2][2][4][2];
#pragma unroll
    for (int a = 0; a < 2; ++a)
#pragma unroll
        for (int b = 0; b < 2; ++b)
#pragma unroll
            for (int m = 0; m < 4; ++m)
#pragma unroll
                for (int n = 0; n < 2; ++n) acc[a][b][m][n] = (f32x4){0.f, 0.f, 0.f, 0.f};
    const int mfma_one = 0x7F7F7F7F;
    bf16x8 At[4][2], B0[2][2], B1[2][2]; v8i_t At8[4], B08[2], B18[2];
    const char* cA = (const char*)g.A + (size_t)cur.pm * tstep; const char* cB = (const char*)g.Bt + (size_t)cur.pn * tstep;
    S.a_ready(cur);
    if constexpr (SP2) {
        PG8_STAGE(PG8_SB(0, 0), cB, voffB); PG8_STAGE(PG8_SB(0, 1), cB + hstep, voffB); PG8_STAGE(PG8_SA(0, 0), cA, voffA); PG8_STAGE(PG8_SA(0, 1), cA + hstep, voffA);
        if (wr == 1) PG8_BAR;
        PG8_WAIT_V(2); PG8_BAR;
        PG8_STAGE(PG8_SB(1, 0), cB + kstep, voffB); PG8_STAGE(PG8_SA(1, 0), cA + kstep, voffA); PG8_STAGE(PG8_SB(1, 1), cB + hstep + kstep, voffB);
        PG8_WAIT_V(6); PG8_BAR;
    } else {
        PG8_STAGE(PG8_SB(0, 0), cB, voffB); PG8_STAGE(PG8_SA(0, 0), cA, voffA); PG8_STAGE(PG8_SB(0, 1), cB + hstep, voffB); PG8_STAGE(PG8_SA(0, 1), cA + hstep, voffA);
        if (wr == 1) PG8_BAR;
        PG8_WAIT_V(4); PG8_BAR;
        PG8_STAGE(PG8_SB(1, 0), cB + kstep, voffB); PG8_STAGE(PG8_SA(1, 0), cA + kstep, voffA); PG8_STAGE(PG8_SB(1, 1), cB + hstep + kstep, voffB);
        PG8_WAIT_V(6); PG8_BAR;
    }
    for (;;) {
        const bool has_next = S.next(ui + 1, nxt);
        const char* nA = has_next ? (const char*)g.A + (size_t)nxt.pm * tstep : cA; const char* nB = has_next ? (const char*)g.Bt + (size_t)nxt.pn * tstep : cB;
#pragma nounroll
        for (int t = 0; t < nt; t += 2) {
            const bool last = (t == nt - 2);
            const char* a1 = cA + (size_t)(t + 1) * kstep;
            const char* a2 = last ? nA : cA + (size_t)(t + 2) * kstep; const char* b2 = last ? nB : cB + (size_t)(t + 2) * kstep;
            const char* a3 = a2 + kstep; const char* b3 = b2 + kstep;
            if (last && has_next) S.a_ready(nxt);
            if constexpr (SP2) {
            PG8_LDB(B0, 0, 0); PG8_LDB(B1, 0, 1); PG8_SCHED; PG8_LDA(At, 0, 0); PG8_STAGE(PG8_SA(1, 1), a1 + hstep, voffA);
            PG8_WAIT_V(8); PG8_WAIT_L(0); PG8_BAR; PG8_MMA(0, 0, At, B0); PG8_MMA(0, 1, At, B1); PG8_BAR; PG8_SCHED;
            PG8_LDA(At, 0, 1); PG8_STAGE(PG8_SB(0, 0), b2, voffB); PG8_STAGE(PG8_SB(0, 1), b2 + hstep, voffB); PG8_STAGE(PG8_SA(0, 0), a2, voffA);
            PG8_WAIT_V(8); PG8_WAIT_L(0); PG8_BAR; PG8_MMA(1, 0, At, B0); PG8_MMA(1, 1, At, B1); PG8_BAR; PG8_SCHED;
            PG8_LDB(B0, 1, 0); PG8_LDB(B1, 1, 1); PG8_SCHED; PG8_LDA(At, 1, 0); PG8_STAGE(PG8_SA(0, 1), a2 + hstep, voffA);
            PG8_WAIT_V(8); PG8_WAIT_L(0); PG8_BAR; PG8_MMA(0, 0, At, B0); PG8_MMA(0, 1, At, B1); PG8_BAR; PG8_SCHED;
            PG8_LDA(At, 1, 1); PG8_STAGE(PG8_SB(1, 0), b3, voffB); PG8_STAGE(PG8_SB(1, 1), b3 + hstep, voffB); PG8_STAGE(PG8_SA(1, 0), a3, voffA);
            PG8_WAIT_V(8); PG8_WAIT_L(0); PG8_BAR; PG8_MMA(1, 0, At, B0); PG8_MMA(1, 1, At, B1); PG8_BAR; PG8_SCHED;
            } else {
            PG8_LDB(B0, 0, 0); PG8_SCHED; PG8_LDA(At, 0, 0); PG8_STAGE(PG8_SA(1, 1), a1 + hstep, voffA);
            PG8_WAIT_L(8); PG8_BAR; PG8_WAIT_L(0); PG8_MMA(0, 0, At, B0); PG8_BAR; PG8_SCHED;
            PG8_LDB(B1, 0, 1); PG8_STAGE(PG8_SB(0, 0), b2, voffB);
            PG8_BAR; PG8_WAIT_L(0); PG8_MMA(0, 1, At, B1); PG8_BAR;
            PG8_LDA(At, 0, 1); PG8_STAGE(PG8_SA(0, 0), a2, voffA);
            PG8_BAR; PG8_WAIT_L(0); PG8_MMA(1, 0, At, B0); PG8_BAR; PG8_SCHED;
            PG8_STAGE(PG8_SB(0, 1), b2 + hstep, voffB);
            PG8_WAIT_V(6); PG8_BAR; PG8_MMA(1, 1, At, B1); PG8_BAR;
            PG8_LDB(B0, 1, 0); PG8_SCHED; PG8_LDA(At, 1, 0); PG8_STAGE(PG8_SA(0, 1), a2 + hstep, voffA);
            PG8_WAIT_L(8); PG8_BAR; PG8_WAIT_L(0); PG8_MMA(0, 0, At, B0); PG8_BAR; PG8_SCHED;
            PG8_LDB(B1, 1, 1); PG8_STAGE(PG8_SB(1, 0), b3, voffB);
            PG8_BAR; PG8_WAIT_L(0); PG8_MMA(0, 1, At, B1); PG8_BAR;
            PG8_LDA(At, 1, 1); PG8_STAGE(PG8_SA(1, 0), a3, voffA);
            PG8_BAR; PG8_WAIT_L(0); PG8_MMA(1, 0, At, B0); PG8_BAR; PG8_SCHED;
            PG8_STAGE(PG8_SB(1, 1), b3 + hstep, voffB);
            PG8_WAIT_V(6); PG8_BAR; PG8_MMA(1, 1, At, B1); PG8_BAR;
            }
        }
        if constexpr (ALIGN_EPI) { if (wr == 0) PG8_BAR; }
        if constexpr (FP8) asm volatile("s_nop 15\n\ts_nop 15" ::: "memory");
        if constexpr (!Epi::AFTER_DRAIN) { E(acc, cur, wr, wc, fr, fq); S.done(cur); }
        if (!has_next) break;
#pragma unroll
        for (int a = 0; a < 2; ++a)
#pragma unroll
            for (int b = 0; b < 2; ++b)
#pragma unroll
                for (int m = 0; m < 4; ++m)
#pragma unroll
                    for (int n = 0; n < 2; ++n) acc[a][b][m][n] = (f32x4){0.f, 0.f, 0.f, 0.f};
        if constexpr (FP8) asm volatile("s_nop 7" ::: "memory");
        cur = nxt; cA = nA; cB = nB; ++ui;
        if constexpr (ALIGN_EPI) { if (wr == 1) PG8_BAR; }
    }
    PG8_WAIT_V(0);
    if constexpr (!ALIGN_EPI) { if (wr == 0) PG8_BAR; }
    PG8_BAR;
    if constexpr (Epi::AFTER_DRAIN) { E.fused(acc, cur, wr, wc, fr, fq, lds, wid, lane); S.done(cur); }
#undef PG8_SA
#undef PG8_SB
#undef PG8_STAGE
#undef PG8_LDA
#undef PG8_LDB
#undef PG8_MMA
#undef PG8_WAIT_V
#undef PG8_WAIT_L
#undef PG8_BAR
#undef PG8_SCHED
}
}


#include <hip/hip_bf16.h>
#include <cmath>
namespace attn_body {
using bf16=__hip_bfloat16;
using bf16x8=__attribute__((ext_vector_type(8)))short;
using s16x4=__attribute__((ext_vector_type(4)))short;
using f32x16=__attribute__((ext_vector_type(16)))float;
using u32x4=__attribute__((ext_vector_type(4)))unsigned;
constexpr int SEQ=2048,D=64,QP=512,KVP=64,OP=1024,KVROWS=2112;
constexpr int NW=8,QBLK=32,QB=QBLK*NW,KVBLK=64,NQB=SEQ/QB,NT=KVROWS/KVBLK;
constexpr int ATTN_UNIT_ROWS=QB;
__device__ __forceinline__ int crow(int r,int hi){return (r&3)+8*(r>>2)+4*hi;}
#define SBAR() __builtin_amdgcn_sched_barrier(0)
__device__ __forceinline__ void tmask(f32x16&p0,f32x16&p1){
  const float NEG=-INFINITY;
  #pragma unroll
  for(int r=8;r<16;++r)p0[r]=NEG;
  #pragma unroll
  for(int r=0;r<16;++r)p1[r]=NEG;
}

constexpr int NSLOT=3, SLOTB=8192;
constexpr int LDS_K=0, LDS_V=NSLOT*SLOTB, LDS_WS=2*NSLOT*SLOTB, LDS_OST=LDS_WS+NW*64*4, LDS_BYTES=LDS_OST+NW*4096;
constexpr float C2=0.125f*1.4426950408889634f;
__device__ __forceinline__ void glds16(const void*gsrc,unsigned lds_dst){unsigned keep;
  asm volatile("s_mov_b32 %0, m0\n\ts_mov_b32 m0, %2\n\ts_nop 0\n\tglobal_load_lds_dwordx4 %1, off\n\ts_mov_b32 m0, %0":"=&s"(keep):"v"(gsrc),"s"(lds_dst):"memory");}
__device__ __forceinline__ float max3f(float a,float b,float c){float r;asm("v_max3_f32 %0, %1, %2, %3":"=v"(r):"v"(a),"v"(b),"v"(c));return r;}
__device__ __forceinline__ float max2f(float a,float b){float r;asm("v_max_f32_e32 %0, %1, %2":"=v"(r):"v"(a),"v"(b));return r;}
__device__ __forceinline__ float fadd_s(float a,float b){float r;asm("v_add_f32_e32 %0, %1, %2":"=v"(r):"v"(a),"v"(b));return r;}
__device__ __forceinline__ float fsub_s(float a,float b){float r;asm("v_sub_f32_e32 %0, %1, %2":"=v"(r):"v"(a),"v"(b));return r;}
typedef float f32x2_t __attribute__((ext_vector_type(2))); typedef float f32x4_t __attribute__((ext_vector_type(4))); typedef __bf16 bf16x2_t __attribute__((ext_vector_type(2)));
__device__ __forceinline__ unsigned cvtpk_s(float lo,float hi){f32x2_t v={lo,hi};bf16x2_t b=__builtin_convertvector(v,bf16x2_t);return __builtin_bit_cast(unsigned,b);}
#define WAIT_BAR(N) asm volatile("s_waitcnt vmcnt(" #N ") lgkmcnt(0)\n\ts_barrier":::"memory")

__device__ __forceinline__ void qkt(f32x16&p0,f32x16&p1,const char*Kslot,const bf16x8*qr,const f32x16&negm,int r32,int hi){
  const char*kb=Kslot+hi*1024+r32*16;
  #pragma unroll
  for(int d0=0;d0<4;++d0){
    const bf16x8 b0=*reinterpret_cast<const bf16x8*>(kb+d0*2048);
    const bf16x8 b1=*reinterpret_cast<const bf16x8*>(kb+d0*2048+512);
    if(d0==0){p0=__builtin_amdgcn_mfma_f32_32x32x16_bf16(b0,qr[0],negm,0,0,0);p1=__builtin_amdgcn_mfma_f32_32x32x16_bf16(b1,qr[0],negm,0,0,0);}
    else{p0=__builtin_amdgcn_mfma_f32_32x32x16_bf16(b0,qr[d0],p0,0,0,0);p1=__builtin_amdgcn_mfma_f32_32x32x16_bf16(b1,qr[d0],p1,0,0,0);}}
}
typedef __attribute__((address_space(3))) const char* lds_cptr;
typedef short v4i16_t __attribute__((ext_vector_type(4)));
__device__ __forceinline__ void kload8(bf16x8*kf,lds_cptr kp){
  kf[0]=*(const __attribute__((address_space(3))) bf16x8*)(kp);      kf[1]=*(const __attribute__((address_space(3))) bf16x8*)(kp+512);
  kf[2]=*(const __attribute__((address_space(3))) bf16x8*)(kp+2048); kf[3]=*(const __attribute__((address_space(3))) bf16x8*)(kp+2560);
  kf[4]=*(const __attribute__((address_space(3))) bf16x8*)(kp+4096); kf[5]=*(const __attribute__((address_space(3))) bf16x8*)(kp+4608);
  kf[6]=*(const __attribute__((address_space(3))) bf16x8*)(kp+6144); kf[7]=*(const __attribute__((address_space(3))) bf16x8*)(kp+6656);
}
__device__ __forceinline__ void kload2(bf16x8*kf,lds_cptr kp,int j){ kf[2*j]=*(const __attribute__((address_space(3))) bf16x8*)(kp+j*2048); kf[2*j+1]=*(const __attribute__((address_space(3))) bf16x8*)(kp+j*2048+512); }
__device__ __forceinline__ s16x4 vtr(lds_cptr p){ return __builtin_bit_cast(s16x4,__builtin_amdgcn_ds_read_tr16_b64_v4i16((__attribute__((address_space(3))) v4i16_t*)p)); }
__device__ __forceinline__ float rowmax(const f32x16&p0,const f32x16&p1){
  float a=max3f(p0[0],p0[1],p1[0]),b=max3f(p0[2],p0[3],p1[1]);a=max3f(a,p1[2],p1[3]);
  #pragma unroll
  for(int r=4;r<16;r+=4){a=max3f(a,p0[r],p0[r+1]);b=max3f(b,p0[r+2],p0[r+3]);a=max3f(a,p1[r],p1[r+1]);b=max3f(b,p1[r+2],p1[r+3]);}
  const float m=max2f(a,b);
  auto rr=__builtin_amdgcn_permlane32_swap(__float_as_uint(m),__float_as_uint(m),false,false);
  return max2f(__uint_as_float(rr[0]),__uint_as_float(rr[1]));
}
__device__ __forceinline__ void pv(f32x16*o,int vb,bf16x8 pa0,bf16x8 pa1,bf16x8 pa2,bf16x8 pa3){
  #pragma unroll
  for(int d0=0;d0<2;++d0){s16x4 lo[4],hi[4];
    #pragma unroll
    for(int ks=0;ks<4;++ks){
      asm volatile("ds_read_b64_tr_b16 %0,%1 offset:%c2":"=&v"(lo[ks]):"v"(vb),"i"(d0*4096+ks*1024):"memory");
      asm volatile("ds_read_b64_tr_b16 %0,%1 offset:%c2":"=&v"(hi[ks]):"v"(vb),"i"(d0*4096+ks*1024+512):"memory");}
    asm volatile("s_waitcnt lgkmcnt(0)":::"memory");SBAR();
    #define PK(k) (bf16x8){lo[k][0],lo[k][1],lo[k][2],lo[k][3],hi[k][0],hi[k][1],hi[k][2],hi[k][3]}
    o[d0]=__builtin_amdgcn_mfma_f32_32x32x16_bf16(pa0,PK(0),o[d0],0,0,0);
    o[d0]=__builtin_amdgcn_mfma_f32_32x32x16_bf16(pa1,PK(1),o[d0],0,0,0);
    o[d0]=__builtin_amdgcn_mfma_f32_32x32x16_bf16(pa2,PK(2),o[d0],0,0,0);
    o[d0]=__builtin_amdgcn_mfma_f32_32x32x16_bf16(pa3,PK(3),o[d0],0,0,0);
    #undef PK
  }
}

#ifndef ATTN_STORE16
#define ATTN_STORE16(p,v) (*(u32x4*)(p)=(v))
#endif
template<int THRL> __device__ __forceinline__ void attn_unit(int b,int h,int qb,const bf16*Q,const bf16*__restrict__ K,const bf16*__restrict__ V,bf16*O,const float*__restrict__ gain,char*shm){
  const int tid=threadIdx.x,lane=tid&63,r32=lane&31,hi=lane>>5; const int wid=__builtin_amdgcn_readfirstlane(tid>>6);
  const long rowbase=(long)b*SEQ; const int q0=qb*QB;
  const bf16*Qw=Q+(rowbase+q0+wid*QBLK)*QP+h*D;
  const bf16*Kh=K+(long)(b*2+(h>>2))*KVROWS*KVP,*Vh=V+(long)(b*2+(h>>2))*KVROWS*KVP;
  const unsigned lds0=(unsigned)(uintptr_t)shm;
  float*wsf=(float*)(shm+LDS_WS)+wid*64;
  const bf16*ksrc=Kh+(long)lane*KVP+wid*8;
  const bf16*vsrc=Vh+(long)(16*(wid&3)+(lane>>2))*KVP+(wid>>2)*32+(lane&3)*8;
  const unsigned kdst=lds0+LDS_K+wid*1024, vdst=lds0+LDS_V+wid*1024;
  #define DMA_K(t,slot) glds16(ksrc+(long)(t)*KVBLK*KVP,(unsigned)__builtin_amdgcn_readfirstlane(kdst+(slot)))
  #define DMA_V(t,slot) glds16(vsrc+(long)(t)*KVBLK*KVP,(unsigned)__builtin_amdgcn_readfirstlane(vdst+(slot)))
  const int vb0=(int)(lds0+LDS_V)+((lane>>4)&1)*32+(lane&3)*8+(4*hi+((lane&15)>>2))*64;
  const char*Kbase=shm+LDS_K; bf16x8 kf[8];
  const lds_cptr shm3=(lds_cptr)shm; const lds_cptr kp0=shm3+LDS_K+hi*1024+r32*16; const lds_cptr vp0=shm3+LDS_V+((lane>>4)&1)*32+(lane&3)*8+(4*hi+((lane&15)>>2))*64;
  DMA_K(0,0);DMA_V(0,0);DMA_K(1,SLOTB);
  bf16x8 qr[4];
  #pragma unroll
  for(int d0=0;d0<4;++d0)qr[d0]=*reinterpret_cast<const bf16x8*>(&Qw[(long)r32*QP+d0*16+hi*8]);
  float mhat=0.f,l_reg=0.f;f32x16 o[2];o[0]=f32x16{};o[1]=f32x16{};f32x16 negm=f32x16{};asm volatile("":"+v"(negm));
  #define CMASK(P0,P1,t) do{}while(0)
  bool resc=false;
  #define START(P0,P1) do{ const float rm=rowmax(P0,P1); resc=false; \
    { const float dl=rm; mhat=fadd_s(mhat,dl); \
      _Pragma("unroll") for(int r=0;r<16;++r){P0[r]=fsub_s(P0[r],dl);P1[r]=fsub_s(P1[r],dl);} \
      _Pragma("unroll") for(int r=0;r<16;++r)negm[r]=-mhat; asm volatile("":"+v"(negm)); } \
    _Pragma("unroll") for(int r=0;r<16;++r)P0[r]=__builtin_amdgcn_exp2f(P0[r]); }while(0)
  #define RESC() do{ if(resc){ asm volatile("s_waitcnt lgkmcnt(0)":::"memory"); \
      _Pragma("unroll") for(int d_=0;d_<2;++d_) _Pragma("unroll") for(int r=0;r<16;++r)o[d_][r]*=wsf[crow(r,hi)]; } }while(0)
  f32x16 pA0,pA1,pB0,pB1;
  int sl_prev=0,sl_cur=0,sl_next=SLOTB;
  #define ROT() do{sl_prev=sl_cur;sl_cur=sl_next;sl_next=(sl_next==(NSLOT-1)*SLOTB)?0:sl_next+SLOTB;}while(0)
  DMA_K(2,2*SLOTB);
  WAIT_BAR(3);
  qkt(pA0,pA1,Kbase,qr,negm,r32,hi);asm volatile("s_nop 15\n\ts_nop 7":"+v"(pA0),"+v"(pA1));CMASK(pA0,pA1,0);
  START(pA0,pA1);
  _Pragma("unroll") for(int r=0;r<16;++r)pA1[r]=__builtin_amdgcn_exp2f(pA1[r]);
  WAIT_BAR(0);
  DMA_K(3,0);DMA_V(1,SLOTB);
  ROT();
  kload8(kf,kp0+sl_cur);
  WAIT_BAR(2);
  s16x4 vlo[8],vhi[8]; u32x4 pw0,pw1,pw2,pw3;
  #define PKW(P,B) cvtpk_s(P[B],P[B+1])
  #define PAF(k) __builtin_bit_cast(bf16x8,pw##k)
  #define VFR(i) (bf16x8){vlo[i][0],vlo[i][1],vlo[i][2],vlo[i][3],vhi[i][0],vhi[i][1],vhi[i][2],vhi[i][3]}
  #define PIN(x) asm volatile("":"+v"(x))
  #define MX3(a,b,c) __builtin_fmaxf(__builtin_fmaxf((a),(b)),(c))
  #define GAPA(MF,A0,A1,A2,A3,W0,W1,PW) do{ MF; sacc+=A0; sacc+=A1; sacc+=A2; sacc+=A3; PIN(sacc); W0; W1; PIN(PW); SBAR(); }while(0)
  #define EX(v) __builtin_amdgcn_exp2f(v)
  #define GAPB(MF,X,B) do{ MF; X[B]=EX(X[B]); X[B+1]=EX(X[B+1]); X[B+2]=EX(X[B+2]); X[B+3]=EX(X[B+3]); PIN(X); SBAR(); }while(0)
  #define VRD(i) do{ vlo[i]=vtr(vp_+(((i)>>2)*4096+((i)&3)*1024)); vhi[i]=vtr(vp_+(((i)>>2)*4096+((i)&3)*1024+512)); }while(0)
  #define KRD(G,j) do{ if(G){ kload2(kf,kp0+sl_next,j); SBAR(); } }while(0)
  #define STEP(C0,C1,P0,P1,t,GK,GV,GL) do{ SBAR(); \
    const lds_cptr vp_=vp0+sl_prev; \
    VRD(0); SBAR(); float sacc=(P0[0]+P0[1]); \
    GAPA(C0=__builtin_amdgcn_mfma_f32_32x32x16_bf16(kf[0],qr[0],negm,0,0,0), P0[2],P0[3],P0[4],P0[5],     pw0[0]=PKW(P0,0), pw0[1]=PKW(P0,2), pw0); \
    VRD(4); SBAR(); GAPA(C1=__builtin_amdgcn_mfma_f32_32x32x16_bf16(kf[1],qr[0],negm,0,0,0), P0[6],P0[7],P0[8],P0[9],     pw0[2]=PKW(P0,4), pw0[3]=PKW(P0,6), pw0); \
    VRD(1); SBAR(); GAPA(C0=__builtin_amdgcn_mfma_f32_32x32x16_bf16(kf[2],qr[1],C0,0,0,0),   P0[10],P0[11],P0[12],P0[13], pw1[0]=PKW(P0,8), pw1[1]=PKW(P0,10), pw1); \
    VRD(5); SBAR(); GAPA(C1=__builtin_amdgcn_mfma_f32_32x32x16_bf16(kf[3],qr[1],C1,0,0,0),   P0[14],P0[15],P1[0],P1[1],   pw1[2]=PKW(P0,12),pw1[3]=PKW(P0,14), pw1); \
    VRD(2); SBAR(); GAPA(C0=__builtin_amdgcn_mfma_f32_32x32x16_bf16(kf[4],qr[2],C0,0,0,0),   P1[2],P1[3],P1[4],P1[5],     pw2[0]=PKW(P1,0), pw2[1]=PKW(P1,2), pw2); \
    VRD(6); SBAR(); GAPA(C1=__builtin_amdgcn_mfma_f32_32x32x16_bf16(kf[5],qr[2],C1,0,0,0),   P1[6],P1[7],P1[8],P1[9],     pw2[2]=PKW(P1,4), pw2[3]=PKW(P1,6), pw2); \
    VRD(3); SBAR(); GAPA(C0=__builtin_amdgcn_mfma_f32_32x32x16_bf16(kf[6],qr[3],C0,0,0,0),   P1[10],P1[11],P1[12],P1[13], pw3[0]=PKW(P1,8), pw3[1]=PKW(P1,10), pw3); \
    VRD(7); SBAR(); GAPA(C1=__builtin_amdgcn_mfma_f32_32x32x16_bf16(kf[7],qr[3],C1,0,0,0),   P1[14],P1[15],0.f,0.f,       pw3[2]=PKW(P1,12),pw3[3]=PKW(P1,14), pw3); \
    l_reg+=sacc; \
    if(GK){DMA_K((t)+3,sl_cur);} if(GV){DMA_V((t)+1,sl_next);} \
    CMASK(C0,C1,t); \
    { float a=MX3(C0[0],C0[1],C1[0]),b=MX3(C0[2],C0[3],C1[1]); a=MX3(a,C1[2],C1[3]); \
      _Pragma("unroll") for(int r=4;r<16;r+=4){a=MX3(a,C0[r],C0[r+1]);b=MX3(b,C0[r+2],C0[r+3]);a=MX3(a,C1[r],C1[r+1]);b=MX3(b,C1[r+2],C1[r+3]);} \
      float rm=__builtin_fmaxf(a,b); { auto rr=__builtin_amdgcn_permlane32_swap(__float_as_uint(rm),__float_as_uint(rm),false,false); rm=__builtin_fmaxf(__uint_as_float(rr[0]),__uint_as_float(rr[1])); } \
      resc=false; \
      if(__builtin_expect(__any(rm>(float)THRL),0)){ const float dl=__builtin_fmaxf(rm,0.f); mhat+=dl; \
        _Pragma("unroll") for(int r=0;r<16;++r){C0[r]-=dl;C1[r]-=dl;} \
        _Pragma("unroll") for(int r=0;r<16;++r)negm[r]=-mhat; asm volatile("":"+v"(negm)); \
        const float f=__builtin_amdgcn_exp2f(-dl); l_reg*=f; if(hi==0)wsf[r32]=f; resc=true; } } \
    SBAR(); \
    GAPB(o[0]=__builtin_amdgcn_mfma_f32_32x32x16_bf16(PAF(0),VFR(0),o[0],0,0,0), C0,0); \
    GAPB(o[1]=__builtin_amdgcn_mfma_f32_32x32x16_bf16(PAF(0),VFR(4),o[1],0,0,0), C0,4); \
    KRD(GL,0); GAPB(o[0]=__builtin_amdgcn_mfma_f32_32x32x16_bf16(PAF(1),VFR(1),o[0],0,0,0), C0,8); \
    KRD(GL,1); GAPB(o[1]=__builtin_amdgcn_mfma_f32_32x32x16_bf16(PAF(1),VFR(5),o[1],0,0,0), C0,12); \
    KRD(GL,2); GAPB(o[0]=__builtin_amdgcn_mfma_f32_32x32x16_bf16(PAF(2),VFR(2),o[0],0,0,0), C1,0); \
    KRD(GL,3); GAPB(o[1]=__builtin_amdgcn_mfma_f32_32x32x16_bf16(PAF(2),VFR(6),o[1],0,0,0), C1,4); \
    GAPB(o[0]=__builtin_amdgcn_mfma_f32_32x32x16_bf16(PAF(3),VFR(3),o[0],0,0,0), C1,8); \
    GAPB(o[1]=__builtin_amdgcn_mfma_f32_32x32x16_bf16(PAF(3),VFR(7),o[1],0,0,0), C1,12); \
    }while(0)
  int t=1;
  #undef CMASK
  #define CMASK(P0,P1,t) do{}while(0)
  for(;t+5<NT;t+=2){
    STEP(pB0,pB1,pA0,pA1,t,true,true,true);     WAIT_BAR(2); RESC(); ROT();
    STEP(pA0,pA1,pB0,pB1,t+1,true,true,true);   WAIT_BAR(2); RESC(); ROT();
  }
  #undef CMASK
  #define CMASK(P0,P1,t) do{ if((t)==NT-1)tmask(P0,P1); }while(0)
  #define ENDW(tt) do{ if((tt)+3<NT){WAIT_BAR(2);} else if((tt)+2<NT){WAIT_BAR(1);} else {WAIT_BAR(0);} }while(0)
  for(;t+1<NT;t+=2){
    STEP(pB0,pB1,pA0,pA1,t,(t+3<NT),(t+1<NT),(t+1<NT));       ENDW(t);   RESC(); ROT();
    STEP(pA0,pA1,pB0,pB1,t+1,(t+4<NT),(t+2<NT),(t+2<NT));     ENDW(t+1); RESC(); ROT();
  }
  static_assert((NT&1)==1&&NT>=7,"odd tile count: the pair loops end on tile NT-1 (scores in buffer A)");
  { float sacc=pA0[0]+pA0[1]; _Pragma("unroll") for(int r=2;r<16;++r)sacc+=pA0[r]; _Pragma("unroll") for(int r=0;r<16;++r)sacc+=pA1[r]; l_reg+=sacc;
    pw0=(u32x4){PKW(pA0,0),PKW(pA0,2),PKW(pA0,4),PKW(pA0,6)};pw1=(u32x4){PKW(pA0,8),PKW(pA0,10),PKW(pA0,12),PKW(pA0,14)};pw2=(u32x4){PKW(pA1,0),PKW(pA1,2),PKW(pA1,4),PKW(pA1,6)};pw3=(u32x4){PKW(pA1,8),PKW(pA1,10),PKW(pA1,12),PKW(pA1,14)};
    SBAR(); pv(o,vb0+sl_prev,PAF(0),PAF(1),PAF(2),PAF(3)); }
  #undef PKW
  #undef PAF
  #undef VFR
  #undef PIN
  #undef MX3
  #undef GAPA
  #undef GAPB
  #undef EX
  #undef VRD
  #undef KRD
  #undef STEP
  #undef ENDW
  {auto rr=__builtin_amdgcn_permlane32_swap(__float_as_uint(l_reg),__float_as_uint(l_reg),false,false);l_reg=__uint_as_float(rr[0])+__uint_as_float(rr[1]);}
  if(hi==0)wsf[32+r32]=l_reg;asm volatile("s_waitcnt lgkmcnt(0)":::"memory");
  float rli[16];
  #pragma unroll
  for(int r=0;r<16;++r)rli[r]=__builtin_amdgcn_rcpf(wsf[32+crow(r,hi)]);
  bf16*Ow=O+(rowbase+q0+wid*QBLK)*OP+h*D;
  { bf16*stg=(bf16*)(shm+LDS_OST)+wid*2048;
    #pragma unroll
    for(int r=0;r<16;++r){const int orow=crow(r,hi);
      #pragma unroll
      for(int d0=0;d0<2;++d0)stg[orow*64+d0*32+r32]=__float2bfloat16(o[d0][r]*rli[r]);}
    asm volatile("s_waitcnt lgkmcnt(0)":::"memory");
    #pragma unroll
    for(int i=0;i<4;++i){const int row=i*8+(lane>>3),ch=lane&7; const u32x4 v=*(const u32x4*)(stg+row*64+ch*8);
      float f[8]; f[0]=__uint_as_float(v.x<<16);f[1]=__uint_as_float(v.x&0xffff0000u);f[2]=__uint_as_float(v.y<<16);f[3]=__uint_as_float(v.y&0xffff0000u);
      f[4]=__uint_as_float(v.z<<16);f[5]=__uint_as_float(v.z&0xffff0000u);f[6]=__uint_as_float(v.w<<16);f[7]=__uint_as_float(v.w&0xffff0000u);
      float ss=0.f; _Pragma("unroll") for(int j=0;j<8;++j)ss+=f[j]*f[j];
      ss+=__shfl_xor(ss,1);ss+=__shfl_xor(ss,2);ss+=__shfl_xor(ss,4);
      const float rs=1.0f/sqrtf(ss*(1.0f/64.0f)+1e-6f); const f32x4_t g0=*(const f32x4_t*)(gain+h*D+ch*8),g1=*(const f32x4_t*)(gain+h*D+ch*8+4);
      u32x4 w; w[0]=cvtpk_s(f[0]*rs*g0[0],f[1]*rs*g0[1]);w[1]=cvtpk_s(f[2]*rs*g0[2],f[3]*rs*g0[3]);w[2]=cvtpk_s(f[4]*rs*g1[0],f[5]*rs*g1[1]);w[3]=cvtpk_s(f[6]*rs*g1[2],f[7]*rs*g1[3]);
      ATTN_STORE16(Ow+(long)row*OP+ch*8,w);} }
  asm volatile("s_waitcnt lgkmcnt(0)\n\ts_barrier":::"memory");
  #undef DMA_K
  #undef DMA_V
  #undef CMASK
  #undef START
  #undef RESC
  #undef ROT
}
constexpr int ATTN_LDS_BYTES=LDS_BYTES;
struct AttnTensors { const bf16* Q; const bf16* K; const bf16* V; bf16* O; const float* gain; };
struct AttnUnit { int b; int h; int qb; };
struct StaticOrder {
  int vcu;
  __device__ __forceinline__ explicit StaticOrder(int grid_,int block):vcu((grid_%8==0)?(block%8)*(grid_/8)+block/8:block),grid(grid_){}
  int grid;
  __device__ __forceinline__ bool next(int i,AttnUnit&u)const{ const int n=i*grid+vcu,pair=n>>5; if(pair>=48)return false; const int s=n&31; u.b=pair>>1; u.h=4*(pair&1)+(s>>3); u.qb=s&7; return true; }
};
template<class Sched,class Side,int THRL=8> __device__ __forceinline__ void attn_phase(char*lds,const AttnTensors&T,const Sched&S,int kside,const Side&side){
  AttnUnit u; int i=0;
  for(;i<kside&&S.next(i,u);++i){ attn_unit<THRL>(u.b,u.h,u.qb,T.Q,T.K,T.V,T.O,T.gain,lds); }
  side();
  for(;S.next(i,u);++i){ attn_unit<THRL>(u.b,u.h,u.qb,T.Q,T.K,T.V,T.O,T.gain,lds); }
}
#undef SBAR
#undef WAIT_BAR
}

typedef __attribute__((address_space(1))) unsigned gu32;
#define XB_TMO      128
#define XB_XCNT(j)  (256  + 64 * (j))
#define XB_XSUB(j)  (1280 + 64 * (j))
#define XB_XGEN(j)  (2304 + 64 * (j))
#define XB_TOP      3328
#define XB_TOPGEN   3392
#define XCD_BAR_WORDS 3456
#define XB_SPIN_CAP (1u << 18)

__device__ __forceinline__ unsigned xb_ld(unsigned* p)              { return __hip_atomic_load(p, __ATOMIC_RELAXED, __HIP_MEMORY_SCOPE_AGENT); }
__device__ __forceinline__ unsigned xb_add(unsigned* p, unsigned v) { return __hip_atomic_fetch_add(p, v, __ATOMIC_RELAXED, __HIP_MEMORY_SCOPE_AGENT); }
__device__ __forceinline__ unsigned xb_xcc_id() { return (unsigned)__builtin_amdgcn_s_getreg((3 << 11) | 20) & 0xFu; }
#define XB_SPIN(cond, bar) do { unsigned _sp = 0; while (cond) { __builtin_amdgcn_s_sleep(1); \
    if ((++_sp & 255u) == 0u) { if (xb_ld(&(bar)[XB_TMO])) break; if (_sp > XB_SPIN_CAP) { atomicAdd(&(bar)[XB_TMO], 1u); break; } } } } while (0)

struct XcdBarrier {
    unsigned* bar; unsigned x;
    volatile LAS unsigned* st;
};

__device__ __forceinline__ XcdBarrier xcd_barrier_post(unsigned* bar, volatile LAS unsigned* st) {
    XcdBarrier b; b.bar = bar; b.x = xb_xcc_id(); b.st = st;
    if (threadIdx.x == 0) (void)xb_add(&bar[XB_XCNT(b.x)], 1u);
    return b;
}
__device__ __forceinline__ void xcd_barrier_complete(unsigned* bar, unsigned x, unsigned& nloc, unsigned& nx) {
    const unsigned G = gridDim.x * gridDim.y * gridDim.z;
    unsigned sum, cnt, mine, sp = 0u;
    for (;;) {
        sum = 0u; cnt = 0u; mine = 0u;
#pragma unroll
        for (unsigned j = 0; j < 16; ++j) { const unsigned c = xb_ld(&bar[XB_XCNT(j)]); sum += c; cnt += (c > 0u) ? 1u : 0u; mine = (j == x) ? c : mine; }
        if (sum == G) break;
        __builtin_amdgcn_s_sleep(1);
        if ((++sp & 255u) == 0u) { if (xb_ld(&bar[XB_TMO])) break; if (sp > XB_SPIN_CAP) { atomicAdd(&bar[XB_TMO], 1u); break; } }
    }
    nloc = mine > 0u ? mine : 1u; nx = cnt > 0u ? cnt : 1u;
}

__device__ __forceinline__ void xcd_barrier(const XcdBarrier& b) {
    asm volatile("s_waitcnt vmcnt(0)" ::: "memory");
    __syncthreads();
    if (threadIdx.x == 0) {
        unsigned* bar = b.bar;
        __builtin_amdgcn_s_waitcnt(0);
        unsigned nloc = b.st[0], nx = b.st[1];
        if (nloc == 0u) { xcd_barrier_complete(bar, b.x, nloc, nx); b.st[0] = nloc; b.st[1] = nx; }
        const unsigned old = xb_add(&bar[XB_XSUB(b.x)], 1u);
        const unsigned gen = old / nloc;
        if (old + 1u == (gen + 1u) * nloc) {
            __builtin_amdgcn_fence(__ATOMIC_RELEASE, "agent");
            asm volatile("s_waitcnt vmcnt(0)" ::: "memory");
            const unsigned og = xb_add(&bar[XB_TOP], 1u);
            const unsigned tg = og / nx;
            if (og + 1u == (tg + 1u) * nx) xb_add(&bar[XB_TOPGEN], 1u);
            else XB_SPIN(xb_ld(&bar[XB_TOPGEN]) == tg, bar);
            __builtin_amdgcn_fence(__ATOMIC_ACQUIRE, "agent");
            xb_add(&bar[XB_XGEN(b.x)], 1u);
            asm volatile("s_waitcnt vmcnt(0)" ::: "memory");
        } else {
            XB_SPIN(xb_ld(&bar[XB_XGEN(b.x)]) == gen, bar);
            __builtin_amdgcn_fence(__ATOMIC_ACQUIRE, "agent");
            asm volatile("s_waitcnt vmcnt(0)" ::: "memory");
        }
    }
    __syncthreads();
}


__global__ void __launch_bounds__(NTHR, 2) enc_fwd(Args a) {
    extern __shared__ __attribute__((aligned(16))) unsigned char lds[];
    cg::grid_group grid = cg::this_grid();
    const int tid = threadIdx.x, lane = tid & 63, wave = __builtin_amdgcn_readfirstlane(tid >> 6);
    const int G = gridDim.x, gw = blockIdx.x * NWAVES + wave, NGW = G * NWAVES;
    const int lo = a.ph_lo, hi = a.ph_hi;
    volatile LAS unsigned* MISC = (volatile LAS unsigned*)((LAS unsigned char*)lds + LDS_BYTES - 64);
    if (tid < 16) MISC[tid] = 0u;
    __syncthreads();
    (void)xcd_barrier_post((unsigned*)(a.ws + WS_CTL) + 4096, MISC);
#define IN(k) (lo <= (k) && (k) < hi)
#ifndef PROBE_X2
#define PROBE_X2 -1
#endif
#define REP(k) for (int rep_ = 0; rep_ < ((k) == PROBE_X2 ? 2 : 1); ++rep_)
#define SEAM(k) do { if (IN(k) && IN((k) + 1)) { if (lo > 1000) grid.sync();   { XcdBarrier bar_; bar_.bar = (unsigned*)(a.ws + WS_CTL) + 4096; bar_.x = xb_xcc_id(); bar_.st = MISC; xcd_barrier(bar_); } } } while (0)
    if (IN(0)) REP(0) { p0_prologue(a, lds, tid, lane, wave); } SEAM(0);
    if (IN(1)) REP(1) { pg8::Gemm g{(const bf16_t*)(a.ws + WS_XA), (const bf16_t*)(a.ws + WS_WIN), NTOK, INW, DM}; pg8::StaticOrder S; S.init(NTOK, INW, G, (int)blockIdx.x);
        pg8::EpiInProj E{(bf16_t*)(a.ws + WS_Z), (bf16_t*)(a.ws + WS_Q), (bf16_t*)(a.ws + WS_KB), (bf16_t*)(a.ws + WS_VB), (const float*)(a.ws + WS_ROPE), a.qg, a.kg};
        kv_meta_rows(a, lane, gw, NGW);
        pg8::gemm_phase<pg8::EpiInProj, pg8::StaticOrder, true, true>((LAS unsigned char*)lds, g, S, E); } SEAM(1);
    if (IN(3)) REP(3) { const attn_body::AttnTensors AT{(const attn_body::bf16*)(a.ws + WS_Q), (const attn_body::bf16*)(a.ws + WS_KB), (const attn_body::bf16*)(a.ws + WS_VB), (attn_body::bf16*)(a.ws + WS_XA) + 512, a.attn_g};
        const attn_body::StaticOrder S(G, (int)blockIdx.x);
        auto side = [&]() { p2_pass(a, lane, gw, NGW);
            __syncthreads(); };
        attn_body::attn_phase<attn_body::StaticOrder>((char*)lds, AT, S, (int)((blockIdx.x >> 3) * 6) >> 5, side); } SEAM(3);
    if (IN(4)) REP(4) { pg8::Gemm g{(const bf16_t*)(a.ws + WS_XA), (const bf16_t*)(a.ws + WS_WOUT), NTOK, DM, DM}; pg8::StaticOrder S; S.init(NTOK, DM, G, (int)blockIdx.x);
        pg8::EpiResidNorm E{a.xp, a.xs, a.out, NBP * SEQ, (bf16_t*)(a.ws + WS_HB), a.ws + WS_X8, (float*)(a.ws + WS_SS), X8SCALE};
        pg8::gemm_phase<pg8::EpiResidNorm, pg8::StaticOrder, true, true>((LAS unsigned char*)lds, g, S, E); } SEAM(4);
    if (IN(6)) REP(6) { pg8::Gemm g{(const bf16_t*)(a.ws + WS_X8), (const bf16_t*)(a.ws + WS_WQ), NTOK, PQ, DM / 2}; pg8::StaticOrder S; S.init(NTOK, PQ, G, (int)blockIdx.x);
        pg8::EpiBf16 E{(bf16_t*)(a.ws + WS_QP), PQ, 1.0f / (X8SCALE * WQSCALE)};
        pg8::gemm_phase<pg8::EpiBf16, pg8::StaticOrder, true, true, true>((LAS unsigned char*)lds, g, S, E); } SEAM(6);
    if (IN(7)) REP(7) { p7_topk(a, lds, tid, lane, wave);
        table_fp4<false>(a.pu, a.ws + WS_UT, (float*)(a.ws + WS_USC), a.g_ffn, gw, NGW, lane);
        table_fp4<true>(a.pv, a.ws + WS_UT + 4 * SLICE4, (float*)(a.ws + WS_VSC), nullptr, gw, NGW, lane);
        __syncthreads(); } SEAM(7);
    if (IN(8)) REP(8) { p8a_u(a, lane, wave); } SEAM(8);
    if (IN(9)) REP(9) { p8c_combine(a, lds, tid); __syncthreads(); } SEAM(9);
    if (IN(10)) REP(10) { p8b_v(a, lds, lane, wave, rep_ == ((10 == PROBE_X2) ? 1 : 0)); }
#undef IN
#undef SEAM
}

extern "C" void kernel_launch(void* const* d_in, const int* in_sizes, int n_in, void* d_out, int out_size, void* d_ws, size_t ws_size, hipStream_t stream) {
    static int grid = 0;
    if (grid == 0) {
        if (n_in != 16 || out_size != NTOK * DM || ws_size < WS_END) { fprintf(stderr, "kernel_launch: unexpected shapes (n_in %d out %d ws %zu)\n", n_in, out_size, ws_size); grid = -1; return; }
        int dev = 0, cus = 0, per_cu = 0;
        (void)hipGetDevice(&dev); (void)hipDeviceGetAttribute(&cus, hipDeviceAttributeMultiprocessorCount, dev);
        (void)hipFuncSetAttribute((const void*)enc_fwd, hipFuncAttributeMaxDynamicSharedMemorySize, LDS_BYTES);
        (void)hipOccupancyMaxActiveBlocksPerMultiprocessor(&per_cu, (const void*)enc_fwd, NTHR, LDS_BYTES);
        if (per_cu < 1) { fprintf(stderr, "kernel_launch: occupancy query says %d blocks/CU\n", per_cu); per_cu = 1; }
        (void)hipGetLastError();
        grid = cus * 1;
    }
    if (grid < 0) return;
    (void)hipMemsetAsync((char*)d_ws + WS_CTL, 0, 64 * 1024, stream);
    Args a{};
    a.xp = (const float*)d_in[0]; a.xs = (const float*)d_in[1]; a.meta = (const float*)d_in[2]; a.g_mix = (const float*)d_in[3]; a.w_in = (const float*)d_in[4];
    a.conv_w = (const float*)d_in[5]; a.qg = (const float*)d_in[6]; a.kg = (const float*)d_in[7]; a.conv_g = (const float*)d_in[8]; a.attn_g = (const float*)d_in[9];
    a.w_out = (const float*)d_in[10]; a.g_ffn = (const float*)d_in[11]; a.wq = (const float*)d_in[12]; a.subk = (const float*)d_in[13]; a.pu = (const float*)d_in[14]; a.pv = (const float*)d_in[15];
    a.out = (float*)d_out; a.ws = (unsigned char*)d_ws;
    constexpr int NL = MK_N_LAUNCHES;
    for (int li = 0; li < NL; ++li) {
        a.ph_lo = (NL == 1) ? 0 : li; a.ph_hi = (NL == 1) ? NPHASE : li + 1;
        void* args[] = {&a};
        hipError_t e = hipLaunchCooperativeKernel((const void*)enc_fwd, dim3(grid), dim3(NTHR), args, LDS_BYTES, stream);
        if (e != hipSuccess) { fprintf(stderr, "kernel_launch: launch %d failed: %s\n", li, hipGetErrorString(e)); break; }
    }
}
```

Measured before the change: 1.353 ms.

## Store residual as fp8 pair, tile PEER query layout, prefetch across phases

Measured after the change: 1.325 ms. -2.0%, faster.

```diff
diff --git a/kernel.hip b/kernel.hip
--- a/kernel.hip
+++ b/kernel.hip
@@ -40,7 +40,7 @@
 constexpr size_t WS_XA = 32 * MiB;
 constexpr size_t WS_EI = WS_XA, WS_GT = WS_XA + 12 * MiB;
 constexpr size_t WS_Z = 128 * MiB;
-constexpr size_t WS_HB = WS_Z;
+constexpr size_t WS_R8 = WS_Z;
 constexpr size_t WS_QP = WS_Z + 96 * MiB;
 constexpr size_t WS_PB = WS_QP;
 constexpr size_t WS_AB = WS_PB + (size_t)4 * 49152 * 128 * 4;
@@ -50,6 +50,7 @@
 constexpr size_t WS_VB = 477 * MiB;
 constexpr size_t WS_END = 490 * MiB;
 constexpr float X8SCALE = 8.0f;
+constexpr float R8SCALE = 16.0f;
 constexpr float WQSCALE = 64.0f;
 constexpr float A8SCALE = 256.0f;
 
@@ -125,11 +126,11 @@
     for (int j = 0; j < 4; ++j) g[j] = gcol ? *(const f32x4*)(gcol + lane * 16 + 4 * j) : (f32x4){1.f, 1.f, 1.f, 1.f};
     if (gw < 16384) {
 #pragma unroll
-        for (int j = 0; j < 4; ++j) v[j] = __builtin_nontemporal_load((const f32x4*)(src + (size_t)gw * DM + lane * 16 + 4 * j)); }
+        for (int j = 0; j < 4; ++j) v[j] = *(const f32x4*)(src + (size_t)gw * DM + lane * 16 + 4 * j); }
     for (int row = gw; row < 16384; row += NGW) {
         { const int rn = row + NGW < 16384 ? row + NGW : row;
 #pragma unroll
-          for (int j = 0; j < 4; ++j) vn[j] = __builtin_nontemporal_load((const f32x4*)(src + (size_t)rn * DM + lane * 16 + 4 * j)); }
+          for (int j = 0; j < 4; ++j) vn[j] = *(const f32x4*)(src + (size_t)rn * DM + lane * 16 + 4 * j); }
         float m = 0.f;
 #pragma unroll
         for (int j = 0; j < 4; ++j) { v[j] = v[j] * g[j]; m = fmaxf(fmaxf(m, fmaxf(fabsf(v[j].x), fabsf(v[j].y))), fmaxf(fabsf(v[j].z), fabsf(v[j].w))); }
@@ -144,11 +145,22 @@
             w1 = __builtin_amdgcn_cvt_scalef32_pk_fp4_f32(w1, v[3].x * inv, v[3].y * inv, 1.0f, 2); w1 = __builtin_amdgcn_cvt_scalef32_pk_fp4_f32(w1, v[3].z * inv, v[3].w * inv, 1.0f, 3);
             *(u32x2*)(rowp + (lane & 15) * 8) = (u32x2){w0, w1};
         } else {
-            unsigned char* gp = rowp + ((lane & 15) >> 2) * 32 + (lane & 3) * 2;
+            unsigned wmv[4];
 #pragma unroll
             for (int m = 0; m < 4; ++m) { unsigned wm = 0u;
                 wm = __builtin_amdgcn_cvt_scalef32_pk_fp4_f32(wm, v[0][m] * inv, v[1][m] * inv, 1.0f, 0); wm = __builtin_amdgcn_cvt_scalef32_pk_fp4_f32(wm, v[2][m] * inv, v[3][m] * inv, 1.0f, 1);
-                *(unsigned short*)(gp + 8 * m) = (unsigned short)wm; }
+                wmv[m] = wm & 0xffffu; }
+            const int me = lane & 3;
+            const unsigned P01 = wmv[0] | (wmv[1] << 16), P23 = wmv[2] | (wmv[3] << 16);
+#define TFIELD(idx) ((((idx) & 2) ? P23 : P01) >> (16 * ((idx) & 1)) & 0xffffu)
+            const unsigned r0 = TFIELD(me);
+            const unsigned r1 = (unsigned)__builtin_amdgcn_mov_dpp((int)TFIELD((me + 3) & 3), 0x39, 0xf, 0xf, true);
+            const unsigned r2 = (unsigned)__builtin_amdgcn_mov_dpp((int)TFIELD((me + 2) & 3), 0x4E, 0xf, 0xf, true);
+            const unsigned r3 = (unsigned)__builtin_amdgcn_mov_dpp((int)TFIELD((me + 1) & 3), 0x93, 0xf, 0xf, true);
+#undef TFIELD
+            const unsigned Q01 = r0 | (r1 << 16), Q23 = r2 | (r3 << 16), QA = __builtin_amdgcn_alignbyte(Q01, Q23, 2), QB = __builtin_amdgcn_alignbyte(Q23, Q01, 2);
+            const unsigned lo = me == 0 ? Q01 : me == 1 ? QA : me == 2 ? Q23 : QB, hi = me == 0 ? Q23 : me == 1 ? QB : me == 2 ? Q01 : QA;
+            *(u32x2*)(rowp + ((lane & 15) >> 2) * 32 + 8 * me) = (u32x2){lo, hi};
         }
         if (lane == 0) scale[row] = s;
 #pragma unroll
@@ -158,6 +170,10 @@
 __device__ __forceinline__ void p0_prologue(const Args& a, unsigned char* lds, int tid, int lane, int wave) {
     const int G = gridDim.x, gw = blockIdx.x * NWAVES + wave, NGW = G * NWAVES;
     float* ldsf = (float*)lds;
+    f32x4 v[4];
+    if (gw < NTOK) { const float* xr = xrow_ptr(a, gw);
+#pragma unroll
+        for (int j = 0; j < 4; ++j) v[j] = __builtin_nontemporal_load((const f32x4*)(xr + (lane + 64 * j) * 4)); }
     if (blockIdx.x < INW / 64) {
         float* xm = ldsf;
         float* red = ldsf + 16 * 1024;
@@ -215,12 +231,9 @@
     }
     {
         bf16_t* XA = (bf16_t*)(a.ws + WS_XA);
-        f32x4 g[4], v[4], vn[4];
+        f32x4 g[4], vn[4];
 #pragma unroll
         for (int j = 0; j < 4; ++j) g[j] = *(const f32x4*)(a.g_mix + (lane + 64 * j) * 4);
-        if (gw < NTOK) { const float* xr = xrow_ptr(a, gw);
-#pragma unroll
-            for (int j = 0; j < 4; ++j) v[j] = __builtin_nontemporal_load((const f32x4*)(xr + (lane + 64 * j) * 4)); }
         for (int r = gw; r < NTOK; r += NGW) {
             { const float* xn = xrow_ptr(a, r + NGW < NTOK ? r + NGW : r);
 #pragma unroll
@@ -352,21 +365,27 @@
     for (int k = 0; k < 16; ++k) ce_desc(t[k], x);
 }
 constexpr int SK_ROW = 272, SK_MAT = 128 * SK_ROW;
-__device__ __forceinline__ void p7_half(const bf16_t* qrow  , const LAS unsigned char* skl  , int hi4, float* T) {
+struct QFrag { bf16x8 q[8]; };
+__device__ __forceinline__ void q_load(QFrag& f, const bf16_t* qrow  ) {
+#pragma unroll
+    for (int ks = 0; ks < 8; ++ks) f.q[ks] = *(const bf16x8*)(qrow + ks * 16);
+}
+__device__ __forceinline__ void p7_half(const QFrag& cur, QFrag& nxt, const bf16_t* nrow, const LAS unsigned char* skl  , int hi4, float* T) {
     f32x16 acc[4];
 #pragma unroll
     for (int nb = 0; nb < 4; ++nb)
 #pragma unroll
         for (int r = 0; r < 16; ++r) acc[nb][r] = 0.f;
-    bf16x8 bq[8];
-#pragma unroll
-    for (int ks = 0; ks < 8; ++ks) bq[ks] = *(const bf16x8*)(qrow + ks * 16);
 #pragma unroll
     for (int ks = 0; ks < 8; ++ks) {
 #pragma unroll
-        for (int nb = 0; nb < 4; ++nb) { const bf16x8 ak = *(const LAS bf16x8*)(skl + nb * 32 * SK_ROW + ks * 32); acc[nb] = __builtin_amdgcn_mfma_f32_32x32x16_bf16(ak, bq[ks], acc[nb], 0, 0, 0); }
+        for (int nb = 0; nb < 4; ++nb) { const bf16x8 ak = *(const LAS bf16x8*)(skl + nb * 32 * SK_ROW + ks * 32); acc[nb] = __builtin_amdgcn_mfma_f32_32x32x16_bf16(ak, cur.q[ks], acc[nb], 0, 0, 0); }
         if (ks & 1) __builtin_amdgcn_sched_barrier(0);
     }
+    if (nrow) {
+#pragma unroll
+        for (int ks = 0; ks < 4; ++ks) nxt.q[ks] = *(const bf16x8*)(nrow + ks * 16); }
+    __builtin_amdgcn_sched_barrier(0);
     float L[16];
 #pragma unroll
     for (int nb = 0; nb < 4; ++nb) {
@@ -378,6 +397,12 @@
 #pragma unroll
             for (int r = 0; r < 16; ++r) L[r] = v[r];
         } else merge_top16(L, v);
+        if (nb == 1) {
+            __builtin_amdgcn_sched_barrier(0);
+            if (nrow) {
+#pragma unroll
+                for (int ks = 4; ks < 8; ++ks) nxt.q[ks] = *(const bf16x8*)(nrow + ks * 16); }
+            __builtin_amdgcn_sched_barrier(0); }
     }
 #pragma unroll
     for (int r = 0; r < 16; ++r) { const unsigned w = __builtin_bit_cast(unsigned, L[r]); T[r] = __builtin_bit_cast(float, w | (unsigned)hi4); }
@@ -393,19 +418,26 @@
     const int r32 = lane & 31, hi = lane >> 5;
     const int hp = blockIdx.x & 3, grp = blockIdx.x >> 2, ngrp = gridDim.x >> 2;
     { const u32x4* src = (const u32x4*)(SUBK + (size_t)hp * 4 * 128 * 128);
-      for (int i = tid; i < 4 * 128 * 16; i += NTHR) { const int row = i >> 4, ch = i & 15; *(LAS u32x4*)((LAS unsigned char*)lds + row * SK_ROW + ch * 16) = src[i]; } }
+      static_assert(4 * 128 * 16 == 16 * NTHR, "sub-key fill: 16 pieces per thread");
+      u32x4 sk[16];
+#pragma unroll
+      for (int k = 0; k < 16; ++k) sk[k] = src[tid + k * NTHR];
+#pragma unroll
+      for (int k = 0; k < 16; ++k) { const int i = tid + k * NTHR, row = i >> 4, ch = i & 15; *(LAS u32x4*)((LAS unsigned char*)lds + row * SK_ROW + ch * 16) = sk[k]; } }
     __syncthreads();
     const LAS unsigned char* skl = (const LAS unsigned char*)lds + r32 * SK_ROW + 16 * hi;
+#define QROW(tk, head, half) (QP + (((size_t)((tk) >> 8) * 8 + (head)) * 256 + ((tk) & 255)) * 256 + (half) * 128 + 8 * hi)
     for (int blk = grp * NWAVES + wave; blk < NTOK / 32; blk += ngrp * NWAVES) {
         const int tok = blk * 32 + r32;
+        QFrag qa, qb; q_load(qa, QROW(tok, 2 * hp, 0));
         const float rs_l2e = 1.4426950408889634f / sqrtf(SSQ[tok] * (1.0f / DM) + EPS);
         float M0[16], M1[16];
         {
             float B0[16], B1[16];
-            p7_half(QP + (size_t)tok * PQ + (2 * hp) * 256 + 8 * hi, skl + 0 * SK_MAT, 4 * hi, M0);
-            p7_half(QP + (size_t)tok * PQ + (2 * hp) * 256 + 128 + 8 * hi, skl + 1 * SK_MAT, 4 * hi, M1);
-            p7_half(QP + (size_t)tok * PQ + (2 * hp + 1) * 256 + 8 * hi, skl + 2 * SK_MAT, 4 * hi, B0);
-            p7_half(QP + (size_t)tok * PQ + (2 * hp + 1) * 256 + 128 + 8 * hi, skl + 3 * SK_MAT, 4 * hi, B1);
+            p7_half(qa, qb, QROW(tok, 2 * hp, 1), skl + 0 * SK_MAT, 4 * hi, M0);
+            p7_half(qb, qa, QROW(tok, 2 * hp + 1, 0), skl + 1 * SK_MAT, 4 * hi, M1);
+            p7_half(qa, qb, QROW(tok, 2 * hp + 1, 1), skl + 2 * SK_MAT, 4 * hi, B0);
+            p7_half(qb, qa, (const bf16_t*)nullptr, skl + 3 * SK_MAT, 4 * hi, B1);
 #pragma unroll
             for (int i = 0; i < 16; ++i) {
                 const auto r0 = __builtin_amdgcn_permlane32_swap(__builtin_bit_cast(unsigned, M0[i]), __builtin_bit_cast(unsigned, B0[i]), false, false);
@@ -535,7 +567,18 @@
     const unsigned short* EIDX = (const unsigned short*)(a.ws + WS_EI); const float* su = (const float*)(a.ws + WS_USC); const float* sv = (const float*)(a.ws + WS_VSC);
     const size_t n4 = (size_t)NTOK * 128 / 4, nth = (size_t)gridDim.x * NTHR;
     LAS float* su_l = (LAS float*)lds; LAS float* sv_l = su_l + 16384;
-    for (int i = tid; i < 16384 / 4; i += NTHR) { *(LAS f32x4*)(su_l + 4 * i) = *(const f32x4*)(su + 4 * i); *(LAS f32x4*)(sv_l + 4 * i) = *(const f32x4*)(sv + 4 * i); }
+    const size_t n8 = n4 / 2; const u32x4* PB4 = (const u32x4*)PB; const u32x4* GATE4 = (const u32x4*)GATE; const u32x4* EIDX4 = (const u32x4*)EIDX; u32x2* AB2 = (u32x2*)AB;
+    u32x4 cp[4], cg, ce; float css; u32x4 np[4], ng, ne; float nss;
+    size_t i = (size_t)blockIdx.x * NTHR + tid;
+    { const size_t i0 = i < n8 ? i : n8 - 1;
+#pragma unroll
+      for (int s2 = 0; s2 < 4; ++s2) cp[s2] = __builtin_nontemporal_load(PB4 + (size_t)s2 * n8 + i0);
+      cg = __builtin_nontemporal_load(GATE4 + i0); ce = __builtin_nontemporal_load(EIDX4 + i0); css = SS[i0 >> 4]; }
+    { f32x4 fu[8], fv[8];
+#pragma unroll
+      for (int k = 0; k < 8; ++k) { fu[k] = *(const f32x4*)(su + 4 * (tid + k * NTHR)); fv[k] = *(const f32x4*)(sv + 4 * (tid + k * NTHR)); }
+#pragma unroll
+      for (int k = 0; k < 8; ++k) { *(LAS f32x4*)(su_l + 4 * (tid + k * NTHR)) = fu[k]; *(LAS f32x4*)(sv_l + 4 * (tid + k * NTHR)) = fv[k]; } }
     __syncthreads();
     float calib;
     { unsigned a1 = 0u; a1 = __builtin_amdgcn_cvt_scalef32_pk_fp4_f32(a1, 1.0f, 1.0f, 1.0f, 0); a1 = __builtin_amdgcn_cvt_scalef32_pk_fp4_f32(a1, 1.0f, 1.0f, 1.0f, 1);
@@ -544,16 +587,28 @@
       const v8i_t av = {(int)a1, (int)a1, (int)a1, (int)a1, 0, 0, 0, 0}, bv = {(int)b1, (int)b1, (int)b1, (int)b1, (int)b1, (int)b1, (int)b1, (int)b1};
       const f32x4 c = __builtin_amdgcn_mfma_scale_f32_16x16x128_f8f6f4(av, bv, (f32x4){0.f, 0.f, 0.f, 0.f}, 4, 0, 0, 0x7F7F7F7F, 0, 0x7F7F7F7F);
       calib = 128.0f / c[0] * (1.0f / X8SCALE); }
-    for (size_t i = (size_t)blockIdx.x * NTHR + tid; i < n4; i += nth) {
-        f32x4 d = {0.f, 0.f, 0.f, 0.f};
-#pragma unroll
-        for (int s2 = 0; s2 < 4; ++s2) { const u32x2 p = __builtin_nontemporal_load(PB + (size_t)s2 * n4 + i); d += (f32x4){bflo(p.x), bfhi(p.x), bflo(p.y), bfhi(p.y)}; }
-        const u32x2 gw2 = __builtin_nontemporal_load(GATE + i); const f32x4 g = {bflo(gw2.x), bfhi(gw2.x), bflo(gw2.y), bfhi(gw2.y)}; const u32x2 ew = __builtin_nontemporal_load((const u32x2*)EIDX + i);
-        const unsigned e[4] = {ew.x & 0xffffu, ew.x >> 16, ew.y & 0xffffu, ew.y >> 16}; float o[4];
-        const float cr = calib / sqrtf(SS[i >> 5] * (1.0f / DM) + EPS);
-#pragma unroll
-        for (int j = 0; j < 4; ++j) { const float z = d[j] * su_l[e[j]] * cr; o[j] = 0.5f * z * (1.0f + erff(z * 0.70710678118654752f)) * g[j] * sv_l[e[j]]; }
-        unsigned w8 = (unsigned)__builtin_amdgcn_cvt_pk_fp8_f32(o[0] * A8SCALE, o[1] * A8SCALE, 0, false); w8 = (unsigned)__builtin_amdgcn_cvt_pk_fp8_f32(o[2] * A8SCALE, o[3] * A8SCALE, (int)w8, true); AB[i] = w8;
+    for (; i < n8; i += nth) {
+        const size_t in = i + nth < n8 ? i + nth : i;
+#pragma unroll
+        for (int s2 = 0; s2 < 4; ++s2) np[s2] = __builtin_nontemporal_load(PB4 + (size_t)s2 * n8 + in);
+        ng = __builtin_nontemporal_load(GATE4 + in); ne = __builtin_nontemporal_load(EIDX4 + in); nss = SS[in >> 4];
+        SCHED_FENCE();
+        float d[8] = {0.f, 0.f, 0.f, 0.f, 0.f, 0.f, 0.f, 0.f};
+#pragma unroll
+        for (int s2 = 0; s2 < 4; ++s2)
+#pragma unroll
+            for (int w = 0; w < 4; ++w) { d[2 * w] += bflo(cp[s2][w]); d[2 * w + 1] += bfhi(cp[s2][w]); }
+        const float cr = calib / sqrtf(css * (1.0f / DM) + EPS);
+        float o[8];
+#pragma unroll
+        for (int j = 0; j < 8; ++j) { const unsigned ej = (j & 1) ? (ce[j >> 1] >> 16) : (ce[j >> 1] & 0xffffu); const float gj = (j & 1) ? bfhi(cg[j >> 1]) : bflo(cg[j >> 1]);
+            const float z = d[j] * su_l[ej] * cr; o[j] = 0.5f * z * (1.0f + erff(z * 0.70710678118654752f)) * gj * sv_l[ej]; }
+        unsigned w0 = (unsigned)__builtin_amdgcn_cvt_pk_fp8_f32(o[0] * A8SCALE, o[1] * A8SCALE, 0, false); w0 = (unsigned)__builtin_amdgcn_cvt_pk_fp8_f32(o[2] * A8SCALE, o[3] * A8SCALE, (int)w0, true);
+        unsigned w1 = (unsigned)__builtin_amdgcn_cvt_pk_fp8_f32(o[4] * A8SCALE, o[5] * A8SCALE, 0, false); w1 = (unsigned)__builtin_amdgcn_cvt_pk_fp8_f32(o[6] * A8SCALE, o[7] * A8SCALE, (int)w1, true);
+        AB2[i] = (u32x2){w0, w1};
+#pragma unroll
+        for (int s2 = 0; s2 < 4; ++s2) cp[s2] = np[s2];
+        cg = ng; ce = ne; css = nss;
     }
 }
 typedef int v2i_t __attribute__((ext_vector_type(2)));
@@ -576,11 +631,13 @@
     }
     asm volatile("s_waitcnt lgkmcnt(0)" ::: "memory");
     if (do_store) {
-        *(GAS f32x4*)(sgpr_ptr((unsigned char*)dst) + (unsigned)lane * 16u) = (f32x4){bflo(rc.h.x) + val[0] * oscale, bfhi(rc.h.x) + val[1] * oscale, bflo(rc.h.y) + val[2] * oscale, bfhi(rc.h.y) + val[3] * oscale};
+        const f32x2 x01 = __builtin_amdgcn_cvt_pk_f32_fp8((int)rc.h.x, false), x23 = __builtin_amdgcn_cvt_pk_f32_fp8((int)rc.h.x, true), r01 = __builtin_amdgcn_cvt_pk_f32_fp8((int)rc.h.y, false), r23 = __builtin_amdgcn_cvt_pk_f32_fp8((int)rc.h.y, true);
+        const float i8 = 1.0f / X8SCALE, ir = 1.0f / (X8SCALE * R8SCALE);
+        *(GAS f32x4*)(sgpr_ptr((unsigned char*)dst) + (unsigned)lane * 16u) = (f32x4){x01[0] * i8 + r01[0] * ir + val[0] * oscale, x01[1] * i8 + r01[1] * ir + val[1] * oscale, x23[0] * i8 + r23[0] * ir + val[2] * oscale, x23[1] * i8 + r23[1] * ir + val[3] * oscale};
     } else asm volatile("" :: "v"(val[0]), "v"(val[1]), "v"(val[2]), "v"(val[3]));
 }
 __device__ __forceinline__ void p8b_v(const Args& a, unsigned char* lds, int lane, int wave, bool do_store) {
-    const unsigned short* EIDX = (const unsigned short*)(a.ws + WS_EI); const unsigned char* AB = a.ws + WS_AB; const bf16_t* HB = (const bf16_t*)(a.ws + WS_HB);
+    const unsigned short* EIDX = (const unsigned short*)(a.ws + WS_EI); const unsigned char* AB = a.ws + WS_AB; const unsigned char* X8 = a.ws + WS_X8; const unsigned char* R8 = a.ws + WS_R8;
     PEER_GEOM();
     const int seg = lane >> 3, c8 = lane & 7, q = lane >> 4;
     const unsigned char* Ts = a.ws + WS_UT + (size_t)(4 + s4) * SLICE4; const unsigned loff = c8 * 16;
@@ -592,9 +649,9 @@
       const v8i_t av = {(int)b1, (int)b1, (int)b1, (int)b1, (int)b1, (int)b1, (int)b1, (int)b1}, bv = {(int)a1, (int)a1, (int)a1, (int)a1, 0, 0, 0, 0};
       const f32x4 c = __builtin_amdgcn_mfma_scale_f32_16x16x128_f8f6f4(av, bv, (f32x4){0.f, 0.f, 0.f, 0.f}, 0, 4, 0, 0x7F7F7F7F, 0, 0x7F7F7F7F);
       oscale = 128.0f / c[0] * (1.0f / A8SCALE); }
-    const unsigned aoff = (unsigned)q * 16u, hoff = (unsigned)(s4 * 256 + 4 * lane) * 2u;
+    const unsigned aoff = (unsigned)q * 16u, hoff = (unsigned)(s4 * 256 + 4 * lane);
 #define REC_LOAD(R, t) do { const GAS unsigned char* ab_ = sgpr_ptr(AB + (size_t)(t) * 128); R.a8[0] = __builtin_nontemporal_load((const GAS u32x4*)(ab_ + aoff)); R.a8[1] = __builtin_nontemporal_load((const GAS u32x4*)(ab_ + (64u + aoff))); \
-        R.h = __builtin_nontemporal_load((const GAS u32x2*)(sgpr_ptr((const unsigned char*)(HB + (size_t)(t) * DM)) + hoff)); } while (0)
+        R.h.x = __builtin_nontemporal_load((const GAS unsigned*)(sgpr_ptr(X8 + (size_t)(t) * DM) + hoff)); R.h.y = __builtin_nontemporal_load((const GAS unsigned*)(sgpr_ptr(R8 + (size_t)(t) * DM) + hoff)); } while (0)
     PMeta mA, mB; u32x4 wA[16], wB[16]; VRec rA, rB;
     pm_load(mA, EIDX, TCL(t_beg), seg); pm_load(mB, EIDX, TCL(t_beg + NWQ), seg);
     rows16_load(wA, Ts, loff, mA); REC_LOAD(rA, TCL(t_beg));
@@ -718,11 +775,11 @@
     static constexpr bool PERM = true, AFTER_DRAIN = false;
     bf16_t* O; int ldc; float scale;
     __device__ __forceinline__ void operator()(const f32x4 (&acc)[2][2][4][2], const Unit& u, int wr, int wc, int fr, int fq) const {
-        const int row0 = u.pm * BM + wr * 64 + fr; const int col0 = u.pn * BM + wc * 32 + 8 * fq;
+        bf16_t* tile = O + (size_t)(u.pm * (ldc / BM) + u.pn) * (BM * BM) + (wr * 64 + fr) * BM + wc * 32 + 8 * fq;
 #pragma unroll
         for (int ai = 0; ai < 2; ++ai)
 #pragma unroll
-            for (int m = 0; m < 4; ++m) { bf16_t* rowp = O + (size_t)(row0 + ai * HALF + m * 16) * ldc + col0;
+            for (int m = 0; m < 4; ++m) { bf16_t* rowp = tile + (ai * HALF + m * 16) * BM;
 #pragma unroll
                 for (int bj = 0; bj < 2; ++bj) { const f32x4 v0 = acc[ai][bj][m][0] * scale, v1 = acc[ai][bj][m][1] * scale;
                     u32x4 w; w.x = cvt_pk_bf16(v0[0], v0[1]); w.y = cvt_pk_bf16(v0[2], v0[3]); w.z = cvt_pk_bf16(v1[0], v1[1]); w.w = cvt_pk_bf16(v1[2], v1[3]);
@@ -731,11 +788,11 @@
 };
 struct EpiResidNorm {
     static constexpr bool PERM = true, AFTER_DRAIN = false;
-    const float* xp; const float* xs; float* out; int split_row; bf16_t* hb; unsigned char* h8; float* ss; float x8scale;
+    const float* xp; const float* xs; float* out; int split_row; unsigned char* r8; unsigned char* h8; float* ss; float x8scale;
     __device__ __forceinline__ const float* xrow(int r, int col0) const { return (r < split_row ? xp + (size_t)r * 1024 : xs + (size_t)(r - split_row) * 1024) + col0; }
     __device__ __forceinline__ void operator()(const f32x4 (&acc)[2][2][4][2], const Unit& u, int wr, int wc, int fr, int fq) const {
         const int col0 = u.pn * BM + wc * 32 + 8 * fq, rbase = u.pm * BM + wr * 64 + fr;
-        f32x4 xv[4][2][2];
+        f32x4 xv[4][2][2]; u32x2 q8[2], p8[2]; u32x4 dq[2], dr[2]; float dsum[3];
 #pragma unroll
         for (int m = 0; m < 4; ++m) { const float* xr = xrow(rbase + m * 16, col0);
 #pragma unroll
@@ -744,7 +801,7 @@
         for (int ai = 0; ai < 2; ++ai)
 #pragma unroll
             for (int m = 0; m < 4; ++m) { const int r = rbase + ai * HALF + m * 16;
-                bf16_t* brow = hb + (size_t)r * 1024 + col0; unsigned char* qrow = h8 + (size_t)r * 1024 + col0; float s = 0.f;
+                float s = 0.f;
                 f32x4 h[2][2];
 #pragma unroll
                 for (int bj = 0; bj < 2; ++bj) { h[bj][0] = xv[m][bj][0] + acc[ai][bj][m][0]; h[bj][1] = xv[m][bj][1] + acc[ai][bj][m][1]; }
@@ -753,13 +810,30 @@
                     for (int bj = 0; bj < 2; ++bj) { xv[m][bj][0] = *(const f32x4*)(xr + bj * HALF); xv[m][bj][1] = *(const f32x4*)(xr + bj * HALF + 4); } }
 #pragma unroll
                 for (int bj = 0; bj < 2; ++bj) { const f32x4 h0 = h[bj][0], h1 = h[bj][1];
-                    u32x4 wb; wb.x = cvt_pk_bf16(h0[0], h0[1]); wb.y = cvt_pk_bf16(h0[2], h0[3]); wb.z = cvt_pk_bf16(h1[0], h1[1]); wb.w = cvt_pk_bf16(h1[2], h1[3]); *(u32x4*)(brow + bj * HALF) = wb;
-                    unsigned w0 = (unsigned)__builtin_amdgcn_cvt_pk_fp8_f32(h0[0] * x8scale, h0[1] * x8scale, 0, false); w0 = (unsigned)__builtin_amdgcn_cvt_pk_fp8_f32(h0[2] * x8scale, h0[3] * x8scale, (int)w0, true);
-                    unsigned w1 = (unsigned)__builtin_amdgcn_cvt_pk_fp8_f32(h1[0] * x8scale, h1[1] * x8scale, 0, false); w1 = (unsigned)__builtin_amdgcn_cvt_pk_fp8_f32(h1[2] * x8scale, h1[3] * x8scale, (int)w1, true);
-                    *(u32x2*)(qrow + bj * HALF) = (u32x2){w0, w1};
+                    const f32x4 g0 = h0 * x8scale, g1 = h1 * x8scale;
+                    unsigned w0 = (unsigned)__builtin_amdgcn_cvt_pk_fp8_f32(g0[0], g0[1], 0, false); w0 = (unsigned)__builtin_amdgcn_cvt_pk_fp8_f32(g0[2], g0[3], (int)w0, true);
+                    unsigned w1 = (unsigned)__builtin_amdgcn_cvt_pk_fp8_f32(g1[0], g1[1], 0, false); w1 = (unsigned)__builtin_amdgcn_cvt_pk_fp8_f32(g1[2], g1[3], (int)w1, true);
+                    const f32x2 d00 = __builtin_amdgcn_cvt_pk_f32_fp8((int)w0, false), d01 = __builtin_amdgcn_cvt_pk_f32_fp8((int)w0, true), d10 = __builtin_amdgcn_cvt_pk_f32_fp8((int)w1, false), d11 = __builtin_amdgcn_cvt_pk_f32_fp8((int)w1, true);
+                    unsigned e0 = (unsigned)__builtin_amdgcn_cvt_pk_fp8_f32((g0[0] - d00[0]) * R8SCALE, (g0[1] - d00[1]) * R8SCALE, 0, false); e0 = (unsigned)__builtin_amdgcn_cvt_pk_fp8_f32((g0[2] - d01[0]) * R8SCALE, (g0[3] - d01[1]) * R8SCALE, (int)e0, true);
+                    unsigned e1 = (unsigned)__builtin_amdgcn_cvt_pk_fp8_f32((g1[0] - d10[0]) * R8SCALE, (g1[1] - d10[1]) * R8SCALE, 0, false); e1 = (unsigned)__builtin_amdgcn_cvt_pk_fp8_f32((g1[2] - d11[0]) * R8SCALE, (g1[3] - d11[1]) * R8SCALE, (int)e1, true);
+                    if (!(m & 1)) { q8[bj] = (u32x2){w0, w1}; p8[bj] = (u32x2){e0, e1}; }
+                    else {
+                        const auto sx = __builtin_amdgcn_permlane16_swap(q8[bj].x, w0, false, false), sy = __builtin_amdgcn_permlane16_swap(q8[bj].y, w1, false, false);
+                        const unsigned ax = sx[0], bx = sx[1], ay = sy[0], by = sy[1];
+                        const size_t qo = (size_t)((fq & 1) ? r : r - 16) * 1024 + (col0 - 8 * (fq & 1)) + bj * HALF;
+                        const auto tx = __builtin_amdgcn_permlane16_swap(p8[bj].x, e0, false, false), ty = __builtin_amdgcn_permlane16_swap(p8[bj].y, e1, false, false);
+                        const unsigned cx = tx[0], dx = tx[1], cy = ty[0], dy = ty[1];
+                        if (ai == 0 && m == 1) { dq[bj] = (u32x4){ax, ay, bx, by}; dr[bj] = (u32x4){cx, cy, dx, dy}; }
+                        else {
+                            if (ai == 0 && m == 3) { const size_t qd = qo - (size_t)32 * 1024; *(u32x4*)(h8 + qd) = dq[bj]; *(u32x4*)(r8 + qd) = dr[bj]; }
+                            *(u32x4*)(h8 + qo) = (u32x4){ax, ay, bx, by};
+                            *(u32x4*)(r8 + qo) = (u32x4){cx, cy, dx, dy}; } }
                     s += ((h0[0] * h0[0] + h0[1] * h0[1]) + (h0[2] * h0[2] + h0[3] * h0[3])) + ((h1[0] * h1[0] + h1[1] * h1[1]) + (h1[2] * h1[2] + h1[3] * h1[3])); }
                 s += __shfl_xor(s, 16); s += __shfl_xor(s, 32);
-                if (fq == 0) atomicAdd(ss + r, s); }
+                if (ai == 0 && m < 3) dsum[m] = s;
+                else { if (ai == 0) { if (fq == 0) { atomicAdd(ss + r - 48, dsum[0]); atomicAdd(ss + r - 32, dsum[1]); atomicAdd(ss + r - 16, dsum[2]); } }
+                       if (fq == 0) atomicAdd(ss + r, s); }
+ }
     }
 };
 struct EpiResid {
@@ -1240,15 +1314,17 @@
     if (IN(0)) REP(0) { p0_prologue(a, lds, tid, lane, wave); } SEAM(0);
     if (IN(1)) REP(1) { pg8::Gemm g{(const bf16_t*)(a.ws + WS_XA), (const bf16_t*)(a.ws + WS_WIN), NTOK, INW, DM}; pg8::StaticOrder S; S.init(NTOK, INW, G, (int)blockIdx.x);
         pg8::EpiInProj E{(bf16_t*)(a.ws + WS_Z), (bf16_t*)(a.ws + WS_Q), (bf16_t*)(a.ws + WS_KB), (bf16_t*)(a.ws + WS_VB), (const float*)(a.ws + WS_ROPE), a.qg, a.kg};
-        kv_meta_rows(a, lane, gw, NGW);
-        pg8::gemm_phase<pg8::EpiInProj, pg8::StaticOrder, true, true>((LAS unsigned char*)lds, g, S, E); } SEAM(1);
+        const int nwg1 = (NTOK / 256) * (INW / 256), rounds1 = (nwg1 + G - 1) / G, nfull1 = nwg1 - (rounds1 - 1) * G;
+        if (nfull1 >= G) kv_meta_rows(a, lane, gw, NGW);
+        pg8::gemm_phase<pg8::EpiInProj, pg8::StaticOrder, true, true>((LAS unsigned char*)lds, g, S, E);
+        if (nfull1 < G && (int)blockIdx.x >= nfull1) kv_meta_rows(a, lane, ((int)blockIdx.x - nfull1) * NWAVES + wave, (G - nfull1) * NWAVES); } SEAM(1);
     if (IN(3)) REP(3) { const attn_body::AttnTensors AT{(const attn_body::bf16*)(a.ws + WS_Q), (const attn_body::bf16*)(a.ws + WS_KB), (const attn_body::bf16*)(a.ws + WS_VB), (attn_body::bf16*)(a.ws + WS_XA) + 512, a.attn_g};
         const attn_body::StaticOrder S(G, (int)blockIdx.x);
         auto side = [&]() { p2_pass(a, lane, gw, NGW);
             __syncthreads(); };
         attn_body::attn_phase<attn_body::StaticOrder>((char*)lds, AT, S, (int)((blockIdx.x >> 3) * 6) >> 5, side); } SEAM(3);
     if (IN(4)) REP(4) { pg8::Gemm g{(const bf16_t*)(a.ws + WS_XA), (const bf16_t*)(a.ws + WS_WOUT), NTOK, DM, DM}; pg8::StaticOrder S; S.init(NTOK, DM, G, (int)blockIdx.x);
-        pg8::EpiResidNorm E{a.xp, a.xs, a.out, NBP * SEQ, (bf16_t*)(a.ws + WS_HB), a.ws + WS_X8, (float*)(a.ws + WS_SS), X8SCALE};
+        pg8::EpiResidNorm E{a.xp, a.xs, a.out, NBP * SEQ, a.ws + WS_R8, a.ws + WS_X8, (float*)(a.ws + WS_SS), X8SCALE};
         pg8::gemm_phase<pg8::EpiResidNorm, pg8::StaticOrder, true, true>((LAS unsigned char*)lds, g, S, E); } SEAM(4);
     if (IN(6)) REP(6) { pg8::Gemm g{(const bf16_t*)(a.ws + WS_X8), (const bf16_t*)(a.ws + WS_WQ), NTOK, PQ, DM / 2}; pg8::StaticOrder S; S.init(NTOK, PQ, G, (int)blockIdx.x);
         pg8::EpiBf16 E{(bf16_t*)(a.ws + WS_QP), PQ, 1.0f / (X8SCALE * WQSCALE)};
```
